# Kernel tuning notes

Measured on AMD Instinct MI355X. Metric: run time of the kernel, lower is better.

## Reference

```python
"""One inference step of a hybrid decoder trunk (1 layer) for a prompt group and a sample group
sharing the same weights.

Layer (pre-RMSNorm, plain residual adds):
  xn = RMSNorm(h)
  z  = xn @ w_in  (single combined projection; columns partitioned among head groups)
      [ q (8x128) | k (8x128) | v (8x128) | g (1024) | u (1024) | vg (1024) ]
  retention head group (8 heads): rotary q/k, multi-scale decay gamma_h = 1 - 2^(-5-h),
      chunkwise-recurrent form (chunk 128), per-head RMS group norm, swish(g) gate -> 1024 ch
  chunk spatial-gating head group (8 groups x 128 ch): u*(W_s[g] vn + b[g]) inside 128-aligned chunks,
      W_s masked lower-triangular (diagonal included), vn = LayerNorm(gelu(vg)) -> 1024 ch
  h = h + concat(ret, gmlp) @ w_o
  ConvFFN: a = RMSNorm(h) @ w_up (2*D_FF), causal depthwise conv width 3 over positions,
      split -> silu(gate) * up -> @ w_down ; h = h + ffn
  per-layer embedding: h = h + (p[i] @ w_ple_proj) * sigmoid(RMSNorm(h) @ w_ple_gate)
Final RMSNorm.

Inputs:
  x_prompt (BATCH, SEQ, D_MODEL), x_sample (DEC_BATCH, DEC_SEQ, D_MODEL)
  p_prompt (DEPTH, BATCH, SEQ, 256), p_sample (DEPTH, DEC_BATCH, DEC_SEQ, 256)
  state_ret  (DEPTH, DEC_BATCH, RET_HEADS, RET_DK, RET_DV)  retention recurrent matrix state
  state_conv (DEPTH, DEC_BATCH, CONV_W-1, 2*D_FF)          last 2 up-projected rows of the ConvFFN
  weights with leading DEPTH axis, g_final (D_MODEL,)
Outputs (tuple):
  y_prompt          (BATCH, SEQ, D_MODEL)
  y_sample          (DEC_BATCH, DEC_SEQ, D_MODEL)
  ret_state_prompt  (DEPTH, BATCH, RET_HEADS, RET_DK, RET_DV)
  conv_state_prompt (DEPTH, BATCH, CONV_W-1, 2*D_FF)
  ret_state_sample  (DEPTH, DEC_BATCH, RET_HEADS, RET_DK, RET_DV)
  conv_state_sample (DEPTH, DEC_BATCH, CONV_W-1, 2*D_FF)
  gm_v_sample       (DEPTH, DEC_BATCH, DEC_SEQ, GM_WIDTH)  normalised v rows of the new chunk
"""
import math
import jax, jax.numpy as jnp
from jax import lax

D_MODEL = 2048
BATCH = 4
SEQ = 2048
DEPTH = 1
DEC_BATCH = 128
DEC_SEQ = 1
PAST_LEN = 16384

RET_HEADS = 8
RET_DK = 128
RET_DV = 128
RET_QK = RET_HEADS * RET_DK
RET_WIDTH = RET_HEADS * RET_DV
RET_CHUNK = 128
GM_GROUPS = 8
GM_GROUP_DIM = 128
GM_WIDTH = GM_GROUPS * GM_GROUP_DIM
GM_CHUNK = 128
MIX_WIDTH = RET_WIDTH + GM_WIDTH
IN_COLS = 2 * RET_QK + 2 * RET_WIDTH + 2 * GM_WIDTH
D_FF = 5632
CONV_W = 3
PLE_DIM = 256
ROPE_THETA = 10000.0
EPS = 1e-6


_SPLITS = [RET_QK, 2 * RET_QK, 2 * RET_QK + RET_WIDTH, 2 * RET_QK + 2 * RET_WIDTH,
           2 * RET_QK + 2 * RET_WIDTH + GM_WIDTH]


def _rmsnorm(x, g):
    x32 = x.astype(jnp.float32)
    y = x32 * lax.rsqrt(jnp.mean(x32 * x32, axis=-1, keepdims=True) + EPS)
    return (y * g.astype(jnp.float32)).astype(x.dtype)


def _layernorm(x, g, b):
    x32 = x.astype(jnp.float32)
    mu = jnp.mean(x32, axis=-1, keepdims=True)
    xc = x32 - mu
    y = xc * lax.rsqrt(jnp.mean(xc * xc, axis=-1, keepdims=True) + EPS)
    return (y * g.astype(jnp.float32) + b.astype(jnp.float32)).astype(x.dtype)


def _rope(x, pos):
    dh = x.shape[-1]
    half = dh // 2
    inv = ROPE_THETA ** (-jnp.arange(0, dh, 2, dtype=jnp.float32) / dh)
    ang = pos.astype(jnp.float32)[:, None] * inv[None, :]
    cos = jnp.cos(ang)[None, :, None, :]
    sin = jnp.sin(ang)[None, :, None, :]
    x1, x2 = x[..., :half], x[..., half:]
    return jnp.concatenate([x1 * cos - x2 * sin, x2 * cos + x1 * sin], axis=-1)


def _ret_chunk_len(L):
    if L % RET_CHUNK == 0:
        return RET_CHUNK
    if L < RET_CHUNK:
        return L
    return math.gcd(L, RET_CHUNK)


def _retention(q, k, v, S0):
    """Chunkwise-recurrent retention, exactly equal to S_t = gamma S_{t-1} + k_t v_t^T, o_t = q_t S_t.
    q, k: (B, L, H, DK) f32; v: (B, L, H, DV) f32; S0: (B, H, DK, DV) f32."""
    B, L, H, _ = q.shape
    c = _ret_chunk_len(L)
    n = L // c
    log_g = jnp.log1p(-jnp.exp2(-5.0 - jnp.arange(H, dtype=jnp.float32)))
    idx = jnp.arange(c, dtype=jnp.float32)
    diff = idx[:, None] - idx[None, :]
    dmask = jnp.where(diff >= 0, jnp.exp(log_g[:, None, None] * jnp.maximum(diff, 0.0)), 0.0)
    q_dec = jnp.exp(log_g[:, None] * (idx + 1.0))[..., None]
    k_dec = jnp.exp(log_g[:, None] * (c - 1.0 - idx))[..., None]
    c_dec = jnp.exp(log_g * c)[:, None, None]

    def to_chunks(t):
        return t.reshape(B, n, c, H, t.shape[-1]).transpose(1, 0, 3, 2, 4)

    def step(S, xs):
        qc, kc, vc = xs
        sc = jnp.einsum('bhid,bhjd->bhij', qc, kc) * dmask
        o = (jnp.einsum('bhij,bhje->bhie', sc, vc)
             + jnp.einsum('bhid,bhde->bhie', qc * q_dec, S))
        S = S * c_dec + jnp.einsum('bhjd,bhje->bhde', kc * k_dec, vc)
        return S, o

    S, o = lax.scan(step, S0, (to_chunks(q), to_chunks(k), to_chunks(v)))
    o = o.transpose(1, 0, 3, 2, 4).reshape(B, L, H, -1)
    return o, S


def _chunk_spatial(vn, ws, bs):
    """Per-group causal position mixing inside 128-aligned chunks.
    vn: (B, L, GM_WIDTH); ws: (G, C, C); bs: (G, C). Position within chunk = t mod C."""
    B, L, C = vn.shape
    c = L if L <= GM_CHUNK else GM_CHUNK
    Lp = -(-L // c) * c
    if Lp != L:
        vn = jnp.pad(vn, ((0, 0), (0, Lp - L), (0, 0)))
    n = Lp // c
    vr = vn.reshape(B, n, c, GM_GROUPS, GM_GROUP_DIM)
    mask = jnp.tril(jnp.ones((c, c), dtype=bool))
    wm = jnp.where(mask[None], ws[:, :c, :c], 0.0).astype(vn.dtype)
    out = jnp.einsum('gts,bnsgd->bntgd', wm, vr) + bs[:, :c].T.astype(vn.dtype)[None, None, :, :, None]
    return out.reshape(B, Lp, C)[:, :L]


def _layer(h, p, pos, S0, conv_buf, g_attn, w_in, gm_ln_g, gm_ln_b, gm_ws, gm_bs, w_o,
           g_ffn, w_up, conv_w, conv_b, w_down, g_ple, w_ple_gate, w_ple_proj):
    B, L, _ = h.shape
    dt = h.dtype
    xn = _rmsnorm(h, g_attn)
    z = xn @ w_in
    q, k, v, g, u, vg = jnp.split(z, _SPLITS, axis=-1)
    q = _rope(q.reshape(B, L, RET_HEADS, RET_DK).astype(jnp.float32), pos)
    k = _rope(k.reshape(B, L, RET_HEADS, RET_DK).astype(jnp.float32), pos) * (RET_DK ** -0.5)
    v = v.reshape(B, L, RET_HEADS, RET_DV).astype(jnp.float32)
    o, S_new = _retention(q, k, v, S0.astype(jnp.float32))
    o = o * lax.rsqrt(jnp.mean(o * o, axis=-1, keepdims=True) + EPS)
    ret_out = o.reshape(B, L, RET_WIDTH).astype(dt) * jax.nn.silu(g)
    u = jax.nn.gelu(u)
    vn = _layernorm(jax.nn.gelu(vg), gm_ln_g, gm_ln_b)
    gm_out = u * _chunk_spatial(vn, gm_ws, gm_bs)
    h = h + jnp.concatenate([ret_out, gm_out], axis=-1) @ w_o
    a = _rmsnorm(h, g_ffn) @ w_up
    a_ext = jnp.concatenate([conv_buf.astype(dt), a], axis=1)
    ac = (a_ext[:, 0:L] * conv_w[0] + a_ext[:, 1:L + 1] * conv_w[1]
          + a_ext[:, 2:L + 2] * conv_w[2] + conv_b)
    gate, up = jnp.split(ac, 2, axis=-1)
    h = h + (jax.nn.silu(gate) * up) @ w_down
    conv_new = a_ext[:, -(CONV_W - 1):]
    h = h + (p.astype(dt) @ w_ple_proj) * jax.nn.sigmoid(_rmsnorm(h, g_ple) @ w_ple_gate)
    return h, S_new, conv_new, vn


def setup_inputs(seed: int = 0) -> dict:
    key = jax.random.key(seed)
    ks = jax.random.split(key, 24)
    f32 = jnp.float32
    nrm = lambda k, shp, s: jax.random.normal(k, shp, f32) * s
    return {
        "x_prompt": nrm(ks[0], (BATCH, SEQ, D_MODEL), 1.0),
        "x_sample": nrm(ks[1], (DEC_BATCH, DEC_SEQ, D_MODEL), 1.0),
        "p_prompt": nrm(ks[2], (DEPTH, BATCH, SEQ, PLE_DIM), 1.0),
        "p_sample": nrm(ks[3], (DEPTH, DEC_BATCH, DEC_SEQ, PLE_DIM), 1.0),
        "state_ret": nrm(ks[4], (DEPTH, DEC_BATCH, RET_HEADS, RET_DK, RET_DV), 0.3),
        "state_conv": nrm(ks[5], (DEPTH, DEC_BATCH, CONV_W - 1, 2 * D_FF), 1.0),
        "g_attn": 1.0 + nrm(ks[6], (DEPTH, D_MODEL), 0.02),
        "w_in": nrm(ks[7], (DEPTH, D_MODEL, IN_COLS), D_MODEL ** -0.5),
        "gm_ln_g": 1.0 + nrm(ks[8], (DEPTH, GM_WIDTH), 0.02),
        "gm_ln_b": nrm(ks[9], (DEPTH, GM_WIDTH), 0.02),
        "gm_ws": nrm(ks[10], (DEPTH, GM_GROUPS, GM_CHUNK, GM_CHUNK), GM_CHUNK ** -0.5),
        "gm_bs": 1.0 + nrm(ks[11], (DEPTH, GM_GROUPS, GM_CHUNK), 0.02),
        "w_o": nrm(ks[12], (DEPTH, MIX_WIDTH, D_MODEL), MIX_WIDTH ** -0.5),
        "g_ffn": 1.0 + nrm(ks[13], (DEPTH, D_MODEL), 0.02),
        "w_up": nrm(ks[14], (DEPTH, D_MODEL, 2 * D_FF), D_MODEL ** -0.5),
        "conv_w": nrm(ks[15], (DEPTH, CONV_W, 2 * D_FF), CONV_W ** -0.5),
        "conv_b": nrm(ks[16], (DEPTH, 2 * D_FF), 0.02),
        "w_down": nrm(ks[17], (DEPTH, D_FF, D_MODEL), D_FF ** -0.5),
        "g_ple": 1.0 + nrm(ks[18], (DEPTH, D_MODEL), 0.02),
        "w_ple_gate": nrm(ks[19], (DEPTH, D_MODEL, D_MODEL), D_MODEL ** -0.5),
        "w_ple_proj": nrm(ks[20], (DEPTH, PLE_DIM, D_MODEL), PLE_DIM ** -0.5),
        "g_final": 1.0 + nrm(ks[21], (D_MODEL,), 0.02),
    }


def reference(x_prompt, x_sample, p_prompt, p_sample, state_ret, state_conv,
              g_attn, w_in, gm_ln_g, gm_ln_b, gm_ws, gm_bs, w_o, g_ffn, w_up, conv_w, conv_b,
              w_down, g_ple, w_ple_gate, w_ple_proj, g_final):
    Bp, Lp, _ = x_prompt.shape
    Bs, Ls, _ = x_sample.shape
    pos_p = jnp.arange(Lp, dtype=jnp.int32)
    pos_s = PAST_LEN + jnp.arange(Ls, dtype=jnp.int32)
    hp, hs = x_prompt, x_sample
    ret_p, conv_p, ret_s, conv_s, gmv_s = [], [], [], [], []
    for i in range(DEPTH):
        w = (g_attn[i], w_in[i], gm_ln_g[i], gm_ln_b[i], gm_ws[i], gm_bs[i], w_o[i],
             g_ffn[i], w_up[i], conv_w[i], conv_b[i], w_down[i], g_ple[i], w_ple_gate[i], w_ple_proj[i])
        S0p = jnp.zeros((Bp, RET_HEADS, RET_DK, RET_DV), jnp.float32)
        cb0p = jnp.zeros((Bp, CONV_W - 1, 2 * D_FF), x_prompt.dtype)
        hp, Sp, cp, _ = _layer(hp, p_prompt[i], pos_p, S0p, cb0p, *w)
        hs, Ss, cs, vs = _layer(hs, p_sample[i], pos_s, state_ret[i], state_conv[i], *w)
        ret_p.append(Sp.astype(state_ret.dtype))
        conv_p.append(cp.astype(state_conv.dtype))
        ret_s.append(Ss.astype(state_ret.dtype))
        conv_s.append(cs.astype(state_conv.dtype))
        gmv_s.append(vs)
    y_prompt = _rmsnorm(hp, g_final)
    y_sample = _rmsnorm(hs, g_final)
    return (y_prompt, y_sample, jnp.stack(ret_p), jnp.stack(conv_p),
            jnp.stack(ret_s), jnp.stack(conv_s), jnp.stack(gmv_s))
```

## Files before the change

### kernel.hip

```cpp
#include <hip/hip_runtime.h>
#include <hip/hip_cooperative_groups.h>
#include <cstdio>
#include <cstdint>
#include <cmath>
namespace cg = cooperative_groups;

#ifndef MK_N_LAUNCHES
#define MK_N_LAUNCHES 1
#endif

namespace pg8 {
#define PG8_LAS __attribute__((address_space(3)))
typedef unsigned short bf16_t;
typedef short bf16x8 __attribute__((ext_vector_type(8)));
typedef float f32x4 __attribute__((ext_vector_type(4)));
typedef unsigned u32x4 __attribute__((ext_vector_type(4)));
constexpr int BM = 256, BK = 64, HALF = 128, HTB = HALF * BK * 2  , STAGE_BYTES = 8 * HTB, NXCD = 8, WGM = 8;

__host__ __device__ __forceinline__ int lds_byte(int r, int c) { const int st = (r >> 4) * 2 + (c >> 5), rr = r & 15, cc = c & 31, ob = rr * 64 + cc * 2; return st * 1024 + (ob ^ (((ob >> 9) & 1) << 5)); }
__host__ __device__ __forceinline__ void stage_rc(int b, int& R, int& C) { const int st = b / 1024, sb = b % 1024, swz = sb ^ (((sb >> 9) & 1) << 5); R = (st >> 1) * 16 + swz / 64; C = (st & 1) * 32 + (swz % 64) / 2; }
__host__ __device__ __forceinline__ int perm32(int rho) { const int n = rho >> 4, i = rho & 15; return 8 * (i >> 2) + 4 * n + (i & 3); }

struct Unit { int pm, pn; };
struct Gemm { const bf16_t* A; const bf16_t* Bt; int M, N, K; };

struct StaticOrder {
    int nM, nN, nwg, G, c;
    __host__ __device__ void init(int M, int N, int G_, int c_) { nM = M / BM; nN = N / BM; nwg = nM * nN; G = G_; c = c_; }
    __host__ __device__ bool next(int i, Unit& u) const {
        const long L = (long)i * G + c; if (L >= nwg) return false;
        int wgid = (int)L; { const int q = nwg / NXCD, r = nwg % NXCD, xcd = wgid % NXCD, off = wgid / NXCD; wgid = (xcd < r ? xcd * (q + 1) : r * (q + 1) + (xcd - r) * q) + off; }
        const int nig = WGM * nN, gid = wgid / nig, fm = gid * WGM, gsz = (nM - fm) < WGM ? (nM - fm) : WGM;
        u.pm = fm + ((wgid % nig) % gsz); u.pn = (wgid % nig) / gsz; return true;
    }
    __device__ __forceinline__ void a_ready(const Unit&) const {}
    __device__ __forceinline__ void done(const Unit&) const {}
};

__device__ __forceinline__ unsigned cvt_pk_bf16(float lo, float hi) { unsigned r; asm volatile("v_cvt_pk_bf16_f32 %0, %1, %2" : "=v"(r) : "v"(lo), "v"(hi)); return r; }
typedef float f32x2 __attribute__((ext_vector_type(2)));

template <class Epi, class Sched, bool ALIGN_EPI = false, bool SP2 = false>
__device__ __forceinline__ void gemm_phase(PG8_LAS unsigned char* lds, const Gemm g, const Sched& S, const Epi& E) {
    const int tid = threadIdx.x, wid = __builtin_amdgcn_readfirstlane(tid >> 6), lane = tid & 63, wr = wid >> 2, wc = wid & 3, fr = lane & 15, fq = lane >> 4;
    const int K = g.K, nt = K / BK;
    unsigned voffA[2], voffB[2];
#pragma unroll
    for (int i = 0; i < 2; ++i) { int R, C; stage_rc(tid * 16 + i * 8192, R, C); const int Rb = Epi::PERM ? ((R & ~31) + perm32(R & 31)) : R;
        voffA[i] = (unsigned)(R * K + C) * 2u; voffB[i] = (unsigned)(Rb * K + C) * 2u; }
    const size_t kstep = (size_t)(BK * 2);
    const size_t hstep = (size_t)HALF * K * 2;
    const size_t tstep = 2 * hstep;
    const unsigned ldsw = (unsigned)wid * 1024u;
    const int aoff = lds_byte(wr * 64 + fr, fq * 8), boff = lds_byte(wc * 32 + fr, fq * 8);
#define PG8_SA(b, h) (((b) * 2 + (h)) * HTB)
#define PG8_SB(b, h) ((4 + (b) * 2 + (h)) * HTB)
#define PG8_STAGE(bufoff, gbase, voff) do { _Pragma("unroll") for (int _i = 0; _i < 2; ++_i) \
        __builtin_amdgcn_global_load_lds((const unsigned*)((const char*)(gbase) + (voff)[_i]), (PG8_LAS unsigned*)(lds + (bufoff) + ldsw + _i * 8192), 16, 0, 0); } while (0)
#define PG8_LDA(dst, b, h) do { _Pragma("unroll") for (int m = 0; m < 4; ++m) _Pragma("unroll") for (int k = 0; k < 2; ++k) dst[m][k] = *(const PG8_LAS bf16x8*)(lds + PG8_SA(b, h) + aoff + m * 2048 + k * 1024); } while (0)
#define PG8_LDB(dst, b, h) do { _Pragma("unroll") for (int n = 0; n < 2; ++n) _Pragma("unroll") for (int k = 0; k < 2; ++k) dst[n][k] = *(const PG8_LAS bf16x8*)(lds + PG8_SB(b, h) + boff + n * 2048 + k * 1024); } while (0)
#define PG8_MMA(ai, bj, At, Bt) do { __builtin_amdgcn_s_setprio(1); _Pragma("unroll") for (int m = 0; m < 4; ++m) _Pragma("unroll") for (int n = 0; n < 2; ++n) _Pragma("unroll") for (int k = 0; k < 2; ++k) \
        acc[ai][bj][m][n] = __builtin_amdgcn_mfma_f32_16x16x32_bf16(Bt[n][k], At[m][k], acc[ai][bj][m][n], 0, 0, 0); __builtin_amdgcn_s_setprio(0); } while (0)
#define PG8_WAIT_V(n) asm volatile("s_waitcnt vmcnt(" #n ")" ::: "memory")
#define PG8_WAIT_L(n) asm volatile("s_waitcnt lgkmcnt(" #n ")" ::: "memory")
#define PG8_BAR __builtin_amdgcn_s_barrier()
#define PG8_SCHED __builtin_amdgcn_sched_barrier(0)
    Unit cur, nxt; int ui = 0;
    if (!S.next(0, cur)) return;
    f32x4 acc[2][2][4][2];
#pragma unroll
    for (int a = 0; a < 2; ++a)
#pragma unroll
        for (int b = 0; b < 2; ++b)
#pragma unroll
            for (int m = 0; m < 4; ++m)
#pragma unroll
                for (int n = 0; n < 2; ++n) acc[a][b][m][n] = (f32x4){0.f, 0.f, 0.f, 0.f};
    bf16x8 At[4][2], B0[2][2], B1[2][2];
    const char* cA = (const char*)g.A + (size_t)cur.pm * tstep; const char* cB = (const char*)g.Bt + (size_t)cur.pn * tstep;
    S.a_ready(cur);
    if constexpr (SP2) {
        PG8_STAGE(PG8_SB(0, 0), cB, voffB); PG8_STAGE(PG8_SB(0, 1), cB + hstep, voffB); PG8_STAGE(PG8_SA(0, 0), cA, voffA); PG8_STAGE(PG8_SA(0, 1), cA + hstep, voffA);
        if (wr == 1) PG8_BAR;
        PG8_WAIT_V(2); PG8_BAR;
        PG8_STAGE(PG8_SB(1, 0), cB + kstep, voffB); PG8_STAGE(PG8_SA(1, 0), cA + kstep, voffA); PG8_STAGE(PG8_SB(1, 1), cB + hstep + kstep, voffB);
        PG8_WAIT_V(6); PG8_BAR;
    } else {
        PG8_STAGE(PG8_SB(0, 0), cB, voffB); PG8_STAGE(PG8_SA(0, 0), cA, voffA); PG8_STAGE(PG8_SB(0, 1), cB + hstep, voffB); PG8_STAGE(PG8_SA(0, 1), cA + hstep, voffA);
        if (wr == 1) PG8_BAR;
        PG8_WAIT_V(4); PG8_BAR;
        PG8_STAGE(PG8_SB(1, 0), cB + kstep, voffB); PG8_STAGE(PG8_SA(1, 0), cA + kstep, voffA); PG8_STAGE(PG8_SB(1, 1), cB + hstep + kstep, voffB);
        PG8_WAIT_V(6); PG8_BAR;
    }
    for (;;) {
        const bool has_next = S.next(ui + 1, nxt);
        const char* nA = has_next ? (const char*)g.A + (size_t)nxt.pm * tstep : cA; const char* nB = has_next ? (const char*)g.Bt + (size_t)nxt.pn * tstep : cB;
        for (int t = 0; t < nt; t += 2) {
            const bool last = (t == nt - 2);
            const char* a1 = cA + (size_t)(t + 1) * kstep;
            const char* a2 = last ? nA : cA + (size_t)(t + 2) * kstep; const char* b2 = last ? nB : cB + (size_t)(t + 2) * kstep;
            const char* a3 = a2 + kstep; const char* b3 = b2 + kstep;
            if (last && has_next) S.a_ready(nxt);
            if constexpr (SP2) {
            PG8_LDB(B0, 0, 0); PG8_LDB(B1, 0, 1); PG8_SCHED; PG8_LDA(At, 0, 0); PG8_STAGE(PG8_SA(1, 1), a1 + hstep, voffA);
            PG8_WAIT_V(8); PG8_WAIT_L(0); PG8_BAR; PG8_MMA(0, 0, At, B0); PG8_MMA(0, 1, At, B1); PG8_BAR; PG8_SCHED;
            PG8_LDA(At, 0, 1); PG8_STAGE(PG8_SB(0, 0), b2, voffB); PG8_STAGE(PG8_SB(0, 1), b2 + hstep, voffB); PG8_STAGE(PG8_SA(0, 0), a2, voffA);
            PG8_WAIT_V(8); PG8_WAIT_L(0); PG8_BAR; PG8_MMA(1, 0, At, B0); PG8_MMA(1, 1, At, B1); PG8_BAR; PG8_SCHED;
            PG8_LDB(B0, 1, 0); PG8_LDB(B1, 1, 1); PG8_SCHED; PG8_LDA(At, 1, 0); PG8_STAGE(PG8_SA(0, 1), a2 + hstep, voffA);
            PG8_WAIT_V(8); PG8_WAIT_L(0); PG8_BAR; PG8_MMA(0, 0, At, B0); PG8_MMA(0, 1, At, B1); PG8_BAR; PG8_SCHED;
            PG8_LDA(At, 1, 1); PG8_STAGE(PG8_SB(1, 0), b3, voffB); PG8_STAGE(PG8_SB(1, 1), b3 + hstep, voffB); PG8_STAGE(PG8_SA(1, 0), a3, voffA);
            PG8_WAIT_V(8); PG8_WAIT_L(0); PG8_BAR; PG8_MMA(1, 0, At, B0); PG8_MMA(1, 1, At, B1); PG8_BAR; PG8_SCHED;
            } else {
            PG8_LDB(B0, 0, 0); PG8_SCHED; PG8_LDA(At, 0, 0); PG8_STAGE(PG8_SA(1, 1), a1 + hstep, voffA);
            PG8_WAIT_L(8); PG8_BAR; PG8_WAIT_L(0); PG8_MMA(0, 0, At, B0); PG8_BAR; PG8_SCHED;
            PG8_LDB(B1, 0, 1); PG8_STAGE(PG8_SB(0, 0), b2, voffB);
            PG8_BAR; PG8_WAIT_L(0); PG8_MMA(0, 1, At, B1); PG8_BAR;
            PG8_LDA(At, 0, 1); PG8_STAGE(PG8_SA(0, 0), a2, voffA);
            PG8_BAR; PG8_WAIT_L(0); PG8_MMA(1, 0, At, B0); PG8_BAR; PG8_SCHED;
            PG8_STAGE(PG8_SB(0, 1), b2 + hstep, voffB);
            PG8_WAIT_V(6); PG8_BAR; PG8_MMA(1, 1, At, B1); PG8_BAR;
            PG8_LDB(B0, 1, 0); PG8_SCHED; PG8_LDA(At, 1, 0); PG8_STAGE(PG8_SA(0, 1), a2 + hstep, voffA);
            PG8_WAIT_L(8); PG8_BAR; PG8_WAIT_L(0); PG8_MMA(0, 0, At, B0); PG8_BAR; PG8_SCHED;
            PG8_LDB(B1, 1, 1); PG8_STAGE(PG8_SB(1, 0), b3, voffB);
            PG8_BAR; PG8_WAIT_L(0); PG8_MMA(0, 1, At, B1); PG8_BAR;
            PG8_LDA(At, 1, 1); PG8_STAGE(PG8_SA(1, 0), a3, voffA);
            PG8_BAR; PG8_WAIT_L(0); PG8_MMA(1, 0, At, B0); PG8_BAR; PG8_SCHED;
            PG8_STAGE(PG8_SB(1, 1), b3 + hstep, voffB);
            PG8_WAIT_V(6); PG8_BAR; PG8_MMA(1, 1, At, B1); PG8_BAR;
            }
        }
        if constexpr (ALIGN_EPI) { if (wr == 0) PG8_BAR; }
        if constexpr (!Epi::AFTER_DRAIN) { E(acc, cur, wr, wc, fr, fq); S.done(cur); }
        if (!has_next) break;
#pragma unroll
        for (int a = 0; a < 2; ++a)
#pragma unroll
            for (int b = 0; b < 2; ++b)
#pragma unroll
                for (int m = 0; m < 4; ++m)
#pragma unroll
                    for (int n = 0; n < 2; ++n) acc[a][b][m][n] = (f32x4){0.f, 0.f, 0.f, 0.f};
        cur = nxt; cA = nA; cB = nB; ++ui;
        if constexpr (ALIGN_EPI) { if (wr == 1) PG8_BAR; }
    }
    PG8_WAIT_V(0);
    if constexpr (!ALIGN_EPI) { if (wr == 0) PG8_BAR; }
    PG8_BAR;
    if constexpr (Epi::AFTER_DRAIN) { E.fused(acc, cur, wr, wc, fr, fq, lds, wid, lane); S.done(cur); }
#undef PG8_SA
#undef PG8_SB
#undef PG8_STAGE
#undef PG8_LDA
#undef PG8_LDB
#undef PG8_MMA
#undef PG8_WAIT_V
#undef PG8_WAIT_L
#undef PG8_BAR
#undef PG8_SCHED
}
}

#define GAS __attribute__((address_space(1)))
#define LAS __attribute__((address_space(3)))
typedef unsigned short bf16;
typedef unsigned v4u __attribute__((ext_vector_type(4)));
typedef unsigned v2u __attribute__((ext_vector_type(2)));
typedef float f32x4 __attribute__((ext_vector_type(4)));
typedef float f32x2 __attribute__((ext_vector_type(2)));
typedef short bf16x8 __attribute__((ext_vector_type(8)));
#define XB_TMO      128
#define XB_XCNT(j)  (256  + 64 * (j))
#define XB_XSUB(j)  (1280 + 64 * (j))
#define XB_XGEN(j)  (2304 + 64 * (j))
#define XB_TOP      3328
#define XB_TOPGEN   3392
#define XCD_BAR_WORDS 3456
#define XB_SPIN_CAP (1u << 18)

__device__ __forceinline__ unsigned xb_ld(unsigned* p)              { return __hip_atomic_load(p, __ATOMIC_RELAXED, __HIP_MEMORY_SCOPE_AGENT); }
__device__ __forceinline__ unsigned xb_add(unsigned* p, unsigned v) { return __hip_atomic_fetch_add(p, v, __ATOMIC_RELAXED, __HIP_MEMORY_SCOPE_AGENT); }
__device__ __forceinline__ unsigned xb_xcc_id() { return (unsigned)__builtin_amdgcn_s_getreg((3 << 11) | 20) & 0xFu; }
#define XB_SPIN(cond, bar) do { unsigned _sp = 0; while (cond) { __builtin_amdgcn_s_sleep(1); \
    if ((++_sp & 255u) == 0u) { if (xb_ld(&(bar)[XB_TMO])) break; if (_sp > XB_SPIN_CAP) { atomicAdd(&(bar)[XB_TMO], 1u); break; } } } } while (0)

struct XcdBarrier {
    unsigned* bar; unsigned x;
    volatile LAS unsigned* st;
};

__device__ __forceinline__ XcdBarrier xcd_barrier_post(unsigned* bar, volatile LAS unsigned* st) {
    XcdBarrier b; b.bar = bar; b.x = xb_xcc_id(); b.st = st;
    if (threadIdx.x == 0) (void)xb_add(&bar[XB_XCNT(b.x)], 1u);
    return b;
}
__device__ __forceinline__ void xcd_barrier_complete(unsigned* bar, unsigned x, unsigned& nloc, unsigned& nx) {
    const unsigned G = gridDim.x * gridDim.y * gridDim.z;
    unsigned sum, cnt, mine, sp = 0u;
    for (;;) {
        sum = 0u; cnt = 0u; mine = 0u;
#pragma unroll
        for (unsigned j = 0; j < 16; ++j) { const unsigned c = xb_ld(&bar[XB_XCNT(j)]); sum += c; cnt += (c > 0u) ? 1u : 0u; mine = (j == x) ? c : mine; }
        if (sum == G) break;
        __builtin_amdgcn_s_sleep(1);
        if ((++sp & 255u) == 0u) { if (xb_ld(&bar[XB_TMO])) break; if (sp > XB_SPIN_CAP) { atomicAdd(&bar[XB_TMO], 1u); break; } }
    }
    nloc = mine > 0u ? mine : 1u; nx = cnt > 0u ? cnt : 1u;
}

__device__ __forceinline__ void xcd_barrier(const XcdBarrier& b) {
    asm volatile("s_waitcnt vmcnt(0)" ::: "memory");
    __syncthreads();
    if (threadIdx.x == 0) {
        unsigned* bar = b.bar;
        __builtin_amdgcn_s_waitcnt(0);
        unsigned nloc = b.st[0], nx = b.st[1];
        if (nloc == 0u) { xcd_barrier_complete(bar, b.x, nloc, nx); b.st[0] = nloc; b.st[1] = nx; }
        const unsigned old = xb_add(&bar[XB_XSUB(b.x)], 1u);
        const unsigned gen = old / nloc;
        if (old + 1u == (gen + 1u) * nloc) {
            __builtin_amdgcn_fence(__ATOMIC_RELEASE, "agent");
            asm volatile("s_waitcnt vmcnt(0)" ::: "memory");
            const unsigned og = xb_add(&bar[XB_TOP], 1u);
            const unsigned tg = og / nx;
            if (og + 1u == (tg + 1u) * nx) xb_add(&bar[XB_TOPGEN], 1u);
            else XB_SPIN(xb_ld(&bar[XB_TOPGEN]) == tg, bar);
            __builtin_amdgcn_fence(__ATOMIC_ACQUIRE, "agent");
            xb_add(&bar[XB_XGEN(b.x)], 1u);
            asm volatile("s_waitcnt vmcnt(0)" ::: "memory");
        } else {
            XB_SPIN(xb_ld(&bar[XB_XGEN(b.x)]) == gen, bar);
            __builtin_amdgcn_fence(__ATOMIC_ACQUIRE, "agent");
            asm volatile("s_waitcnt vmcnt(0)" ::: "memory");
        }
    }
    __syncthreads();
}

constexpr int MP = 8192, MS = 128, MT = MP + MS, D = 2048, NIN = 6144, NUP = 11264, DFF = 5632, PLE = 256, SEQ = 2048, NH = 8;
constexpr float EPS = 1e-6f;
constexpr int NPHASE = 10;
constexpr size_t MiB = 1u << 20;
constexpr size_t WS_BAR = 0, BAR_BYTES = 16384;
constexpr size_t WS_SS1 = 64 * 1024, WS_SS2 = 128 * 1024, WS_SS3 = 192 * 1024, WS_STATS = 256 * 1024;
constexpr size_t WS_ROPE = 1 * MiB, WS_ROPES = 2 * MiB;
constexpr size_t WS_WIN = 4 * MiB, WS_WO = 28 * MiB, WS_WUP = 36 * MiB, WS_WDN = 80 * MiB, WS_WG = 102 * MiB, WS_WP = 110 * MiB;
constexpr size_t WS_AB = 112 * MiB, WS_PB = 145 * MiB, WS_MIX = 150 * MiB, WS_Z = 183 * MiB, WS_ACT = 183 * MiB, WS_KV = 281 * MiB, WS_PP = 281 * MiB;
constexpr size_t WS_RAW = 313 * MiB, WS_AS = 335 * MiB, WS_END = 346 * MiB;
static_assert(WS_AB + (size_t)MT * D * 2 <= WS_PB && WS_PB + (size_t)MT * PLE * 2 <= WS_MIX && WS_MIX + (size_t)MT * D * 2 <= WS_Z, "ws map 1");
static_assert(WS_Z + (size_t)MT * NIN * 2 <= WS_KV && WS_ACT + (size_t)MT * DFF * 2 <= WS_KV && WS_KV + (size_t)512 * 16384 * 4 <= WS_RAW, "ws map 2");
static_assert(WS_RAW + (size_t)128 * 4 * NUP * 4 <= WS_AS && WS_AS + (size_t)MS * NUP * 4 <= WS_END && WS_PP + (size_t)MT * D * 4 <= WS_END, "ws map 3");
constexpr size_t O_RETP = 17039360, O_CONVP = 17563648, O_RETS = 17653760, O_CONVS = 34430976, O_GMV = 37314560, O_END = 37445632;
constexpr int LDS_BYTES = 147456, MISC_OFF = LDS_BYTES - 256;
constexpr int LDP = 136;
constexpr int TILE_B = 128 * LDP * 2;

struct Params { const float* in[22]; float* out; unsigned char* ws; float log2g[8]; float invf[64]; int ph_lo, ph_hi, use_cg, pad; };

#define LDS_WAIT() asm volatile("s_waitcnt lgkmcnt(0)" ::: "memory")
__device__ __forceinline__ float lo16(unsigned u) { return __uint_as_float(u << 16); }
__device__ __forceinline__ float hi16(unsigned u) { return __uint_as_float(u & 0xffff0000u); }
__device__ __forceinline__ float bf2f(bf16 b) { return __uint_as_float((unsigned)b << 16); }
__device__ __forceinline__ unsigned pk2(float lo, float hi) { return pg8::cvt_pk_bf16(lo, hi); }
__device__ __forceinline__ bf16 f2bf(float f) { return (bf16)(pg8::cvt_pk_bf16(f, 0.f) & 0xffffu); }
__device__ __forceinline__ float sigmoid_(float x) { return __builtin_amdgcn_rcpf(1.0f + __builtin_amdgcn_exp2f(-1.44269504089f * x)); }
__device__ __forceinline__ float silu_(float x) { return x * sigmoid_(x); }
__device__ __forceinline__ float gelu_(float x) { return x * sigmoid_(1.5957691216f * (x + 0.044715f * x * x * x)); }
__device__ __forceinline__ float wave_sum(float v) {
#pragma unroll
    for (int o = 1; o < 64; o <<= 1) v += __shfl_xor(v, o);
    return v;
}
__device__ __forceinline__ void atomic_addf(float* p, float v) { (void)__hip_atomic_fetch_add(p, v, __ATOMIC_RELAXED, __HIP_MEMORY_SCOPE_AGENT); }
template <int CTRL> __device__ __forceinline__ float dppf(float x) { return __int_as_float(__builtin_amdgcn_update_dpp(0, __float_as_int(x), CTRL, 0xf, 0xf, false)); }

using pg8::Unit;
struct EpiZ {
    static constexpr bool PERM = true, AFTER_DRAIN = false;
    bf16* Z;
    __device__ __forceinline__ void operator()(const f32x4 (&acc)[2][2][4][2], const Unit& u, int wr, int wc, int fr, int fq) const {
        const int row0 = u.pm * 256 + wr * 64 + fr, col0 = u.pn * 256 + wc * 32 + 8 * fq;
        const int mode = u.pn < 12 ? 0 : (u.pn < 16 ? 1 : 2);
#pragma unroll
        for (int ai = 0; ai < 2; ++ai)
#pragma unroll
            for (int m = 0; m < 4; ++m) { bf16* rowp = Z + (size_t)(row0 + ai * 128 + m * 16) * NIN + col0;
#pragma unroll
                for (int bj = 0; bj < 2; ++bj) { f32x4 v0 = acc[ai][bj][m][0], v1 = acc[ai][bj][m][1];
                    if (mode == 1) {
#pragma unroll
                        for (int j = 0; j < 4; ++j) { v0[j] = silu_(v0[j]); v1[j] = silu_(v1[j]); } }
                    else if (mode == 2) {
#pragma unroll
                        for (int j = 0; j < 4; ++j) { v0[j] = gelu_(v0[j]); v1[j] = gelu_(v1[j]); } }
                    v4u w; w.x = pk2(v0[0], v0[1]); w.y = pk2(v0[2], v0[3]); w.z = pk2(v1[0], v1[1]); w.w = pk2(v1[2], v1[3]);
                    *(v4u*)(rowp + bj * 128) = w; } }
    }
};
struct EpiRes {
    static constexpr bool PERM = false, AFTER_DRAIN = false;
    const float* base; float* out; bf16* hb; float* ss;
    __device__ __forceinline__ void operator()(const f32x4 (&acc)[2][2][4][2], const Unit& u, int wr, int wc, int fr, int fq) const {
        const int row0 = u.pm * 256 + wr * 64 + fr, col0 = u.pn * 256 + wc * 32 + 4 * fq;
#pragma unroll
        for (int ai = 0; ai < 2; ++ai)
#pragma unroll
            for (int m = 0; m < 4; ++m) { const int row = row0 + ai * 128 + m * 16; const size_t off = (size_t)row * D + col0; float s = 0.f;
#pragma unroll
                for (int bj = 0; bj < 2; ++bj)
#pragma unroll
                    for (int n = 0; n < 2; ++n) { const f32x4 o = *(const f32x4*)(base + off + bj * 128 + n * 16) + acc[ai][bj][m][n];
                        *(f32x4*)(out + off + bj * 128 + n * 16) = o; v2u w; w.x = pk2(o[0], o[1]); w.y = pk2(o[2], o[3]); *(v2u*)(hb + off + bj * 128 + n * 16) = w;
                        s += (o[0] * o[0] + o[1] * o[1]) + (o[2] * o[2] + o[3] * o[3]); }
                s += __shfl_xor(s, 16); s += __shfl_xor(s, 32);
                if (fq == 0) atomic_addf(ss + row, s);
                asm volatile("" ::: "memory"); }
    }
};
struct EpiPP {
    static constexpr bool PERM = false, AFTER_DRAIN = false;
    float* pp;
    __device__ __forceinline__ void operator()(const f32x4 (&acc)[2][2][4][2], const Unit& u, int wr, int wc, int fr, int fq) const {
        const int row0 = u.pm * 256 + wr * 64 + fr, col0 = u.pn * 256 + wc * 32 + 4 * fq;
#pragma unroll
        for (int ai = 0; ai < 2; ++ai)
#pragma unroll
            for (int m = 0; m < 4; ++m) { float* rowp = pp + (size_t)(row0 + ai * 128 + m * 16) * D + col0;
#pragma unroll
                for (int bj = 0; bj < 2; ++bj)
#pragma unroll
                    for (int n = 0; n < 2; ++n) *(f32x4*)(rowp + bj * 128 + n * 16) = acc[ai][bj][m][n]; }
    }
};
struct EpiGate {
    static constexpr bool PERM = false, AFTER_DRAIN = false;
    const float* pp; float* h; const float* ss2; float* ss3;
    __device__ __forceinline__ void operator()(const f32x4 (&acc)[2][2][4][2], const Unit& u, int wr, int wc, int fr, int fq) const {
        const int row0 = u.pm * 256 + wr * 64 + fr, col0 = u.pn * 256 + wc * 32 + 4 * fq;
#pragma unroll
        for (int ai = 0; ai < 2; ++ai)
#pragma unroll
            for (int m = 0; m < 4; ++m) { const int row = row0 + ai * 128 + m * 16; const size_t off = (size_t)row * D + col0; float s = 0.f;
                const float r2 = __builtin_amdgcn_rsqf(ss2[row] * (1.0f / D) + EPS);
#pragma unroll
                for (int bj = 0; bj < 2; ++bj)
#pragma unroll
                    for (int n = 0; n < 2; ++n) { const f32x4 hv = *(const f32x4*)(h + off + bj * 128 + n * 16), pv = *(const f32x4*)(pp + off + bj * 128 + n * 16); const f32x4 a = acc[ai][bj][m][n]; f32x4 o;
#pragma unroll
                        for (int j = 0; j < 4; ++j) o[j] = hv[j] + pv[j] * sigmoid_(r2 * a[j]);
                        *(f32x4*)(h + off + bj * 128 + n * 16) = o; s += (o[0] * o[0] + o[1] * o[1]) + (o[2] * o[2] + o[3] * o[3]); asm volatile("" ::: "memory"); }
                s += __shfl_xor(s, 16); s += __shfl_xor(s, 32);
                if (fq == 0) atomic_addf(ss3 + row, s);
                asm volatile("" ::: "memory"); }
    }
};
struct EpiUp {
    static constexpr bool PERM = false, AFTER_DRAIN = false;
    bf16* act; float* raw; const float* ss1; const float* cw; const float* cb;
    __device__ __forceinline__ void operator()(const f32x4 (&acc)[2][2][4][2], const Unit& u, int wr, int wc, int fr, int fq) const {
        const int row0 = u.pm * 256 + wr * 64 + fr;
        float rs[2][4];
#pragma unroll
        for (int ai = 0; ai < 2; ++ai)
#pragma unroll
            for (int m = 0; m < 4; ++m) rs[ai][m] = __builtin_amdgcn_rsqf(ss1[row0 + ai * 128 + m * 16] * (1.0f / D) + EPS);
#pragma unroll
        for (int n = 0; n < 2; ++n) {
            const int cg_ = u.pn * 128 + wc * 32 + 16 * n + 4 * fq;
            const f32x4 w0g = *(const f32x4*)(cw + cg_), w1g = *(const f32x4*)(cw + NUP + cg_), w2g = *(const f32x4*)(cw + 2 * NUP + cg_), bg = *(const f32x4*)(cb + cg_);
            const f32x4 w0u = *(const f32x4*)(cw + DFF + cg_), w1u = *(const f32x4*)(cw + NUP + DFF + cg_), w2u = *(const f32x4*)(cw + 2 * NUP + DFF + cg_), bu = *(const f32x4*)(cb + DFF + cg_);
#pragma unroll
            for (int ai = 0; ai < 2; ++ai) {
                f32x4 pg = {0.f, 0.f, 0.f, 0.f}, pu = {0.f, 0.f, 0.f, 0.f};
#pragma unroll
                for (int m = 0; m < 4; ++m) {
                    const int row = row0 + ai * 128 + m * 16;
                    const f32x4 g = acc[ai][0][m][n] * rs[ai][m], up = acc[ai][1][m][n] * rs[ai][m];
                    if (m == 0 && fr < 2) { float* rp = raw + ((size_t)(row >> 6) * 4 + 2 + fr) * NUP + cg_; *(f32x4*)rp = g; *(f32x4*)(rp + DFF) = up; }
                    if (m == 3 && fr >= 14) { float* rp = raw + ((size_t)(row >> 6) * 4 + (fr - 14)) * NUP + cg_; *(f32x4*)rp = g; *(f32x4*)(rp + DFF) = up; }
                    f32x4 o;
#pragma unroll
                    for (int j = 0; j < 4; ++j) {
                        const float g1 = dppf<0x121>(fr == 15 ? pg[j] : g[j]), g2 = dppf<0x122>(fr >= 14 ? pg[j] : g[j]);
                        const float u1 = dppf<0x121>(fr == 15 ? pu[j] : up[j]), u2 = dppf<0x122>(fr >= 14 ? pu[j] : up[j]);
                        const float ag = w0g[j] * g2 + w1g[j] * g1 + w2g[j] * g[j] + bg[j];
                        const float au = w0u[j] * u2 + w1u[j] * u1 + w2u[j] * up[j] + bu[j];
                        o[j] = silu_(ag) * au; }
                    v2u w; w.x = pk2(o[0], o[1]); w.y = pk2(o[2], o[3]);
                    *(v2u*)(act + (size_t)row * DFF + cg_) = w;
                    pg = g; pu = up; } } }
    }
};

template <int RT, class F>
__device__ __forceinline__ void skinny_gemm(LAS unsigned char* lds, const bf16* A, const bf16* Bt, int N, int K, int u0, int ustride, const F& f) {
    const int tid = threadIdx.x, lane = tid & 63, w = tid >> 6, fr = lane & 15, fq = lane >> 4;
    constexpr int nrb = 8 / RT, ROWS = 16 * RT;
    const int nunits = nrb * (N / 32), kw = K / 8;
    LAS float* red = (LAS float*)lds;
    for (int u = u0; u < nunits; u += ustride) {
        const int rb = u % nrb, cb = u / nrb, row0 = rb * ROWS, col0 = cb * 32;
        f32x4 acc[RT][2];
#pragma unroll
        for (int rt = 0; rt < RT; ++rt) { acc[rt][0] = (f32x4){0.f, 0.f, 0.f, 0.f}; acc[rt][1] = (f32x4){0.f, 0.f, 0.f, 0.f}; }
        const bf16* ap = A + (size_t)(row0 + fr) * K + w * kw + 8 * fq;
        const bf16* bp = Bt + (size_t)(col0 + fr) * K + w * kw + 8 * fq;
#pragma unroll 2
        for (int k = 0; k < kw; k += 32) {
            const bf16x8 b0 = *(const bf16x8*)(bp + k), b1 = *(const bf16x8*)(bp + (size_t)16 * K + k);
#pragma unroll
            for (int rt = 0; rt < RT; ++rt) { const bf16x8 av = *(const bf16x8*)(ap + (size_t)rt * 16 * K + k);
                acc[rt][0] = __builtin_amdgcn_mfma_f32_16x16x32_bf16(b0, av, acc[rt][0], 0, 0, 0);
                acc[rt][1] = __builtin_amdgcn_mfma_f32_16x16x32_bf16(b1, av, acc[rt][1], 0, 0, 0); }
        }
#pragma unroll
        for (int rt = 0; rt < RT; ++rt)
#pragma unroll
            for (int ct = 0; ct < 2; ++ct) *(LAS f32x4*)(red + (w * ROWS + 16 * rt + fr) * 32 + 16 * ct + 4 * fq) = acc[rt][ct];
        __syncthreads();
#pragma unroll
        for (int it = 0; it < RT; ++it) { const int e = tid + 512 * it, r = e >> 5, c = e & 31; float v = 0.f;
#pragma unroll
            for (int ww = 0; ww < 8; ++ww) v += red[(ww * ROWS + r) * 32 + c];
            f(row0 + r, col0 + c, v); }
        __syncthreads();
    }
}
__device__ __forceinline__ float half_wave_sum(float v) {
#pragma unroll
    for (int o = 1; o < 32; o <<= 1) v += __shfl_xor(v, o);
    return v;
}

__device__ __forceinline__ void transpose_item(const float* W, int K, int N, const float* g, bf16* WT, bool upmap, LAS float* scr, int item, int lane) {
    const int nblk = N / 64, kb = item / nblk, nb = item % nblk, k0 = 64 * kb, n0 = 64 * nb;
    const float* src = W + (size_t)k0 * N + n0 + lane;
#pragma unroll
    for (int h = 0; h < 2; ++h) {
        float v[32];
#pragma unroll
        for (int i = 0; i < 32; ++i) v[i] = src[(size_t)(32 * h + i) * N];
#pragma unroll
        for (int i = 0; i < 32; ++i) { float x = v[i]; if (g) x *= g[k0 + 32 * h + i]; scr[(32 * h + i) * 65 + lane] = x; }
    }
    LDS_WAIT(); asm volatile("" ::: "memory");
    const int c = lane & 7;
#pragma unroll
    for (int j = 0; j < 8; ++j) { const int n = (lane >> 3) + 8 * j; const LAS float* s = scr + (8 * c) * 65 + n;
        v4u o; o.x = pk2(s[0 * 65], s[1 * 65]); o.y = pk2(s[2 * 65], s[3 * 65]); o.z = pk2(s[4 * 65], s[5 * 65]); o.w = pk2(s[6 * 65], s[7 * 65]);
        int R = n0 + n; if (upmap) { const int half = R >= DFF ? 1 : 0, jj = R - half * DFF; R = 256 * (jj >> 7) + 128 * half + (jj & 127); }
        *(v4u*)(WT + (size_t)R * K + k0 + 8 * c) = o; }
    LDS_WAIT(); asm volatile("" ::: "memory");
}
__device__ __forceinline__ void rms_row_to_bf16(const float* xrow, bf16* orow, int lane) {
    const f32x4* xr = (const f32x4*)xrow + lane;
    f32x4 v[8]; float s = 0.f;
#pragma unroll
    for (int j = 0; j < 8; ++j) { v[j] = xr[64 * j]; s += (v[j][0] * v[j][0] + v[j][1] * v[j][1]) + (v[j][2] * v[j][2] + v[j][3] * v[j][3]); }
    const float r = __builtin_amdgcn_rsqf(wave_sum(s) * (1.0f / D) + EPS);
    v2u* o8 = (v2u*)orow + lane;
#pragma unroll
    for (int j = 0; j < 8; ++j) { v2u w; w.x = pk2(v[j][0] * r, v[j][1] * r); w.y = pk2(v[j][2] * r, v[j][3] * r); o8[64 * j] = w; }
}

__device__ __forceinline__ void mm128(f32x4 (&acc)[8], const LAS bf16* A, const LAS bf16* B, int wave, int fr, int fq) {
#pragma unroll
    for (int ks = 0; ks < 4; ++ks) {
        const bf16x8 a = *(const LAS bf16x8*)(A + (16 * wave + fr) * LDP + 32 * ks + 8 * fq);
#pragma unroll
        for (int ct = 0; ct < 8; ++ct) { const bf16x8 b = *(const LAS bf16x8*)(B + (16 * ct + fr) * LDP + 32 * ks + 8 * fq);
            acc[ct] = __builtin_amdgcn_mfma_f32_16x16x32_bf16(b, a, acc[ct], 0, 0, 0); }
    }
}
template <bool TRANS, bool DEC>
__device__ __forceinline__ void stage_rope(LAS bf16* dst, const bf16* zb, const float* rope, float scale, float l2g, int tid) {
#pragma unroll
    for (int it = 0; it < 2; ++it) { const int idx = tid + 512 * it, j = idx >> 3, d8 = idx & 7;
        const v4u x1 = *(const v4u*)(zb + (size_t)j * NIN + 8 * d8), x2 = *(const v4u*)(zb + (size_t)j * NIN + 64 + 8 * d8);
        const f32x4* rp = (const f32x4*)(rope + (size_t)(j * 64 + 8 * d8) * 2);
        float sc = scale; if (DEC) sc *= __builtin_amdgcn_exp2f(l2g * (float)(127 - j));
        float o1[8], o2[8];
#pragma unroll
        for (int p = 0; p < 4; ++p) { const f32x4 cs = rp[p]; const float a0 = lo16(x1[p]), a1 = hi16(x1[p]), b0 = lo16(x2[p]), b1 = hi16(x2[p]);
            o1[2 * p] = (a0 * cs[0] - b0 * cs[1]) * sc; o2[2 * p] = (b0 * cs[0] + a0 * cs[1]) * sc;
            o1[2 * p + 1] = (a1 * cs[2] - b1 * cs[3]) * sc; o2[2 * p + 1] = (b1 * cs[2] + a1 * cs[3]) * sc; }
        if (!TRANS) { v4u w1, w2;
#pragma unroll
            for (int p = 0; p < 4; ++p) { w1[p] = pk2(o1[2 * p], o1[2 * p + 1]); w2[p] = pk2(o2[2 * p], o2[2 * p + 1]); }
            *(LAS v4u*)(dst + j * LDP + 8 * d8) = w1; *(LAS v4u*)(dst + j * LDP + 64 + 8 * d8) = w2; }
        else {
#pragma unroll
            for (int i = 0; i < 8; ++i) { dst[(8 * d8 + i) * LDP + j] = f2bf(o1[i]); dst[(64 + 8 * d8 + i) * LDP + j] = f2bf(o2[i]); } }
    }
}
__device__ __forceinline__ void stage_T(LAS bf16* dst, const bf16* zb, int tid) {
#pragma unroll
    for (int it = 0; it < 4; ++it) { const int idx = tid + 512 * it, j = idx >> 4, c8 = idx & 15;
        const v4u x = *(const v4u*)(zb + (size_t)j * NIN + 8 * c8);
#pragma unroll
        for (int p = 0; p < 4; ++p) { dst[(8 * c8 + 2 * p) * LDP + j] = (bf16)(x[p] & 0xffffu); dst[(8 * c8 + 2 * p + 1) * LDP + j] = (bf16)(x[p] >> 16); } }
}

__global__ void __launch_bounds__(512, 2) mk_fwd(Params a) {
    extern __shared__ __attribute__((aligned(16))) unsigned char lds_raw[];
    LAS unsigned char* lds = (LAS unsigned char*)lds_raw;
    const int tid = threadIdx.x, lane = tid & 63, wave = __builtin_amdgcn_readfirstlane(tid >> 6), fr = lane & 15, fq = lane >> 4;
    const int G = gridDim.x, blk = blockIdx.x;
    const int gw = blk * 8 + wave, NGW = G * 8;
    const int gt = blk * 512 + tid, NGT = G * 512;
    unsigned char* ws = a.ws;
    const float* x_p = a.in[0]; const float* x_s = a.in[1]; const float* p_p = a.in[2]; const float* p_s = a.in[3];
    const float* state_ret = a.in[4]; const float* state_conv = a.in[5];
    const float* gm_ln_g = a.in[8]; const float* gm_ln_b = a.in[9]; const float* gm_ws = a.in[10]; const float* gm_bs = a.in[11];
    const float* conv_w = a.in[15]; const float* conv_b = a.in[16]; const float* g_final = a.in[21];
    float* out = a.out;
    float* SS1 = (float*)(ws + WS_SS1); float* SS2 = (float*)(ws + WS_SS2); float* SS3 = (float*)(ws + WS_SS3); float* STATS = (float*)(ws + WS_STATS);
    float* ROPE = (float*)(ws + WS_ROPE); float* ROPES = (float*)(ws + WS_ROPES);
    bf16* Win_t = (bf16*)(ws + WS_WIN); bf16* Wo_t = (bf16*)(ws + WS_WO); bf16* Wup_t = (bf16*)(ws + WS_WUP); bf16* Wdn_t = (bf16*)(ws + WS_WDN); bf16* Wg_t = (bf16*)(ws + WS_WG); bf16* Wp_t = (bf16*)(ws + WS_WP);
    bf16* AB = (bf16*)(ws + WS_AB); bf16* PB = (bf16*)(ws + WS_PB); bf16* MIX = (bf16*)(ws + WS_MIX); bf16* Z = (bf16*)(ws + WS_Z); bf16* ACT = (bf16*)(ws + WS_ACT);
    float* KV = (float*)(ws + WS_KV); float* PP = (float*)(ws + WS_PP); float* RAW = (float*)(ws + WS_RAW); float* AS = (float*)(ws + WS_AS);

    volatile LAS unsigned* MISC = (volatile LAS unsigned*)(lds + MISC_OFF);
    if (tid < 64) MISC[tid] = 0u;
    __syncthreads();
    XcdBarrier bar; bar.bar = (unsigned*)(ws + WS_BAR); bar.x = 0; bar.st = nullptr;
    if (MK_N_LAUNCHES == 1) bar = xcd_barrier_post((unsigned*)(ws + WS_BAR), MISC + 8);
    const int lo = a.ph_lo, hi = a.ph_hi;
#ifndef PHMASK
#define PHMASK 0xffff
#endif
#define IN(k) (((PHMASK >> (k)) & 1) && lo <= (k) && (k) < hi)
#define SEAM(k) do { if (IN(k) && IN((k) + 1)) { if (a.use_cg) cg::this_grid().sync(); else xcd_barrier(bar); } } while (0)

    if (IN(0)) {
        LAS float* scr = (LAS float*)(lds + wave * 16640);
        constexpr int I_IN = (D / 64) * (NIN / 64), I_O = (D / 64) * (D / 64), I_UP = (D / 64) * (NUP / 64), I_DN = (DFF / 64) * (D / 64), I_G = I_O, I_P = (PLE / 64) * (D / 64);
        constexpr int NITEMS = I_IN + I_O + I_UP + I_DN + I_G + I_P;
        for (int it = gw; it < NITEMS; it += NGW) {
            int r = it;
            if (r < I_UP) { transpose_item(a.in[14], D, NUP, a.in[13], Wup_t, true, scr, r, lane); continue; } r -= I_UP;
            if (r < I_IN) { transpose_item(a.in[7], D, NIN, a.in[6], Win_t, false, scr, r, lane); continue; } r -= I_IN;
            if (r < I_DN) { transpose_item(a.in[17], DFF, D, nullptr, Wdn_t, false, scr, r, lane); continue; } r -= I_DN;
            if (r < I_O) { transpose_item(a.in[12], D, D, nullptr, Wo_t, false, scr, r, lane); continue; } r -= I_O;
            if (r < I_G) { transpose_item(a.in[19], D, D, a.in[18], Wg_t, false, scr, r, lane); continue; } r -= I_G;
            transpose_item(a.in[20], PLE, D, nullptr, Wp_t, false, scr, r, lane);
        }
        for (int m = gw; m < MT; m += NGW) rms_row_to_bf16(m < MP ? x_p + (size_t)m * D : x_s + (size_t)(m - MP) * D, AB + (size_t)m * D, lane);
        for (int i = gt; i < MT * PLE / 4; i += NGT) { const f32x4 v = i < MP * PLE / 4 ? ((const f32x4*)p_p)[i] : ((const f32x4*)p_s)[i - MP * PLE / 4]; v2u w; w.x = pk2(v[0], v[1]); w.y = pk2(v[2], v[3]); ((v2u*)PB)[i] = w; }
        for (int i = gt; i < SEQ * 64 + 64; i += NGT) { const int pos = i < SEQ * 64 ? (i >> 6) : 16384, fi = i & 63;
            const float ang = (float)pos * a.invf[fi]; double t = (double)ang * 0.15915494309189535; t -= __builtin_rint(t); const float rev = (float)t;
            float* dst = i < SEQ * 64 ? ROPE + 2 * (size_t)i : ROPES + 2 * fi; dst[0] = __builtin_amdgcn_cosf(rev); dst[1] = __builtin_amdgcn_sinf(rev); }
        for (int i = gt; i < MT; i += NGT) { SS1[i] = 0.f; SS2[i] = 0.f; SS3[i] = 0.f; }
    }
    SEAM(0);

    if (IN(1)) {
        { pg8::Gemm g{AB, Win_t, MP, NIN, D}; pg8::StaticOrder S; S.init(MP, NIN, G, blk); EpiZ E{Z};
          pg8::gemm_phase<EpiZ, pg8::StaticOrder, true, true>(lds, g, S, E); }
        auto f = [&](int s, int n, float v) { const float o = n < 3072 ? v : (n < 4096 ? silu_(v) : gelu_(v)); Z[(size_t)(MP + s) * NIN + n] = f2bf(o); };
        skinny_gemm<2>(lds, AB + (size_t)MP * D, Win_t, NIN, D, blk, G, f);
    }
    SEAM(1);

    if (IN(2)) {
        { LAS float* qs = (LAS float*)lds; LAS float* ks = qs + 128; LAS float* vs = ks + 128; LAS float* red = vs + 128;
          for (int u = blk; u < MS * NH; u += G) { const int s = u >> 3, h = u & 7; const bf16* zr = Z + (size_t)(MP + s) * NIN;
            if (tid < 64) { const float c = ROPES[2 * tid], sn = ROPES[2 * tid + 1];
                const float q1 = bf2f(zr[128 * h + tid]), q2 = bf2f(zr[128 * h + 64 + tid]), k1 = bf2f(zr[1024 + 128 * h + tid]), k2 = bf2f(zr[1024 + 128 * h + 64 + tid]);
                qs[tid] = q1 * c - q2 * sn; qs[tid + 64] = q2 * c + q1 * sn; ks[tid] = (k1 * c - k2 * sn) * 0.08838834764831845f; ks[tid + 64] = (k2 * c + k1 * sn) * 0.08838834764831845f; }
            else if (tid < 192) vs[tid - 64] = bf2f(zr[2048 + 128 * h + tid - 64]);
            __syncthreads();
            const int e4 = tid & 31, dg = tid >> 5; const float gamma = 1.0f - __builtin_amdgcn_exp2f((float)(-5 - h));
            const f32x4 vv = *(const LAS f32x4*)(vs + 4 * e4); f32x4 o = {0.f, 0.f, 0.f, 0.f};
            const float* S0 = state_ret + (size_t)u * 16384 + 4 * e4; float* S1 = out + O_RETS + (size_t)u * 16384 + 4 * e4;
            f32x4 s0[8];
#pragma unroll
            for (int i = 0; i < 8; ++i) s0[i] = *(const f32x4*)(S0 + (dg + 16 * i) * 128);
#pragma unroll
            for (int i = 0; i < 8; ++i) { const int d = dg + 16 * i; const f32x4 sn = s0[i] * gamma + vv * ks[d]; *(f32x4*)(S1 + d * 128) = sn; o += sn * qs[d]; }
            *(LAS f32x4*)(red + dg * 128 + 4 * e4) = o;
            __syncthreads();
            if (tid < 64) { float o0 = 0.f, o1 = 0.f;
#pragma unroll
                for (int i = 0; i < 16; ++i) { o0 += red[i * 128 + 2 * tid]; o1 += red[i * 128 + 2 * tid + 1]; }
                const float r = __builtin_amdgcn_rsqf(wave_sum(o0 * o0 + o1 * o1) * (1.0f / 128.0f) + EPS);
                const unsigned gg = *(const unsigned*)(zr + 3072 + 128 * h + 2 * tid);
                *(unsigned*)(MIX + (size_t)(MP + s) * D + 128 * h + 2 * tid) = pk2(o0 * r * lo16(gg), o1 * r * hi16(gg)); }
            __syncthreads(); } }
        { LAS bf16* Kt = (LAS bf16*)lds; LAS bf16* Vt = (LAS bf16*)(lds + TILE_B);
          for (int u = blk; u < 512; u += G) { const int b = u >> 7, h = (u >> 4) & 7, c = u & 15; const size_t R0 = (size_t)b * SEQ + 128 * c;
            stage_rope<true, true>(Kt, Z + R0 * NIN + 1024 + 128 * h, ROPE + (size_t)(128 * c) * 128, 0.08838834764831845f, a.log2g[h], tid);
            stage_T(Vt, Z + R0 * NIN + 2048 + 128 * h, tid);
            __syncthreads();
            f32x4 acc[8];
#pragma unroll
            for (int ct = 0; ct < 8; ++ct) acc[ct] = (f32x4){0.f, 0.f, 0.f, 0.f};
            mm128(acc, Kt, Vt, wave, fr, fq);
            float* kv = KV + (size_t)u * 16384 + (16 * wave + fr) * 128 + 4 * fq;
#pragma unroll
            for (int ct = 0; ct < 8; ++ct) *(f32x4*)(kv + 16 * ct) = acc[ct];
            __syncthreads(); } }
        for (int row = gw; row < MT; row += NGW) { const bf16* p = Z + (size_t)row * NIN + 5120 + 16 * lane; const v4u x0 = *(const v4u*)p, x1 = *(const v4u*)(p + 8);
            float v[16];
#pragma unroll
            for (int j = 0; j < 4; ++j) { v[2 * j] = lo16(x0[j]); v[2 * j + 1] = hi16(x0[j]); v[8 + 2 * j] = lo16(x1[j]); v[8 + 2 * j + 1] = hi16(x1[j]); }
            float s = 0.f;
#pragma unroll
            for (int j = 0; j < 16; ++j) s += v[j];
            const float mean = wave_sum(s) * (1.0f / 1024.0f); float q = 0.f;
#pragma unroll
            for (int j = 0; j < 16; ++j) { v[j] -= mean; q += v[j] * v[j]; }
            const float rstd = __builtin_amdgcn_rsqf(wave_sum(q) * (1.0f / 1024.0f) + EPS);
            if (row < MP) { if (lane == 0) { STATS[2 * row] = mean; STATS[2 * row + 1] = rstd; } }
            else { const int s_ = row - MP, c0 = 16 * lane, grp = lane >> 3; const float w00 = gm_ws[grp * 16384], b0 = gm_bs[grp * 128];
                const bf16* up = Z + (size_t)row * NIN + 4096 + c0; const v4u u0 = *(const v4u*)up, u1 = *(const v4u*)(up + 8);
                float uu[16];
#pragma unroll
                for (int j = 0; j < 4; ++j) { uu[2 * j] = lo16(u0[j]); uu[2 * j + 1] = hi16(u0[j]); uu[8 + 2 * j] = lo16(u1[j]); uu[8 + 2 * j + 1] = hi16(u1[j]); }
                float vn[16], mo[16];
#pragma unroll
                for (int j = 0; j < 16; ++j) { vn[j] = v[j] * rstd * gm_ln_g[c0 + j] + gm_ln_b[c0 + j]; mo[j] = uu[j] * (w00 * vn[j] + b0); }
                float* gv = out + O_GMV + (size_t)s_ * 1024 + c0;
#pragma unroll
                for (int j = 0; j < 4; ++j) *(f32x4*)(gv + 4 * j) = (f32x4){vn[4 * j], vn[4 * j + 1], vn[4 * j + 2], vn[4 * j + 3]};
                v4u w0, w1;
#pragma unroll
                for (int j = 0; j < 4; ++j) { w0[j] = pk2(mo[2 * j], mo[2 * j + 1]); w1[j] = pk2(mo[8 + 2 * j], mo[8 + 2 * j + 1]); }
                bf16* mp = MIX + (size_t)row * D + 1024 + c0; *(v4u*)mp = w0; *(v4u*)(mp + 8) = w1; } }
    }
    SEAM(2);

    if (IN(3)) {
        LAS bf16* T0 = (LAS bf16*)lds; LAS bf16* T1 = (LAS bf16*)(lds + TILE_B); LAS bf16* T2 = (LAS bf16*)(lds + 2 * TILE_B); LAS bf16* T3 = (LAS bf16*)(lds + 3 * TILE_B);
        for (int u = blk; u < 512; u += G) { const int b = u >> 7, h = (u >> 4) & 7, c = u & 15; const size_t R0 = (size_t)b * SEQ + 128 * c; const float l2g = a.log2g[h];
            stage_rope<false, false>(T0, Z + R0 * NIN + 128 * h, ROPE + (size_t)(128 * c) * 128, 1.0f, 0.f, tid);
            stage_rope<false, false>(T1, Z + R0 * NIN + 1024 + 128 * h, ROPE + (size_t)(128 * c) * 128, 0.08838834764831845f, 0.f, tid);
            stage_T(T2, Z + R0 * NIN + 2048 + 128 * h, tid);
            { const float Gc = __builtin_amdgcn_exp2f(l2g * 128.0f); const float* kvb = KV + (size_t)(u - c) * 16384;
              f32x4 sp[8];
#pragma unroll
              for (int i = 0; i < 8; ++i) sp[i] = (f32x4){0.f, 0.f, 0.f, 0.f};
              for (int j = 0; j < c; ++j) {
#pragma unroll
                  for (int i = 0; i < 8; ++i) sp[i] = sp[i] * Gc + *(const f32x4*)(kvb + (size_t)j * 16384 + 4 * (tid + 512 * i)); }
              if (c == 15) {
#pragma unroll
                  for (int i = 0; i < 8; ++i) *(f32x4*)(out + O_RETP + (size_t)(b * 8 + h) * 16384 + 4 * (tid + 512 * i)) = sp[i] * Gc + *(const f32x4*)(kvb + (size_t)15 * 16384 + 4 * (tid + 512 * i)); }
#pragma unroll
              for (int i = 0; i < 8; ++i) { const int ch = tid + 512 * i, d = ch >> 5, e4 = ch & 31;
#pragma unroll
                  for (int t = 0; t < 4; ++t) T3[(4 * e4 + t) * LDP + d] = f2bf(sp[i][t]); } }
            __syncthreads();
            f32x4 acc2[8], acc1[8];
#pragma unroll
            for (int ct = 0; ct < 8; ++ct) { acc2[ct] = (f32x4){0.f, 0.f, 0.f, 0.f}; acc1[ct] = (f32x4){0.f, 0.f, 0.f, 0.f}; }
            mm128(acc2, T0, T3, wave, fr, fq);
            mm128(acc1, T0, T1, wave, fr, fq);
            __syncthreads();
            const int i_ = 16 * wave + fr;
#pragma unroll
            for (int ct = 0; ct < 8; ++ct) { float sv[4];
#pragma unroll
                for (int t = 0; t < 4; ++t) { const int j = 16 * ct + 4 * fq + t; sv[t] = i_ >= j ? acc1[ct][t] * __builtin_amdgcn_exp2f(l2g * (float)(i_ - j)) : 0.f; }
                v2u w; w.x = pk2(sv[0], sv[1]); w.y = pk2(sv[2], sv[3]); *(LAS v2u*)(T1 + i_ * LDP + 16 * ct + 4 * fq) = w; }
            __syncthreads();
#pragma unroll
            for (int ct = 0; ct < 8; ++ct) acc1[ct] = (f32x4){0.f, 0.f, 0.f, 0.f};
            mm128(acc1, T1, T2, wave, fr, fq);
            const float qd = __builtin_amdgcn_exp2f(l2g * (float)(i_ + 1)); float ssq = 0.f;
#pragma unroll
            for (int ct = 0; ct < 8; ++ct) { acc1[ct] = acc1[ct] + acc2[ct] * qd; ssq += (acc1[ct][0] * acc1[ct][0] + acc1[ct][1] * acc1[ct][1]) + (acc1[ct][2] * acc1[ct][2] + acc1[ct][3] * acc1[ct][3]); }
            ssq += __shfl_xor(ssq, 16); ssq += __shfl_xor(ssq, 32);
            const float rn = __builtin_amdgcn_rsqf(ssq * (1.0f / 128.0f) + EPS);
            const bf16* gp = Z + (R0 + i_) * NIN + 3072 + 128 * h + 4 * fq; bf16* mp = MIX + (R0 + i_) * D + 128 * h + 4 * fq;
#pragma unroll
            for (int ct = 0; ct < 8; ++ct) { const v2u gg = *(const v2u*)(gp + 16 * ct); v2u w;
                w.x = pk2(acc1[ct][0] * rn * lo16(gg.x), acc1[ct][1] * rn * hi16(gg.x)); w.y = pk2(acc1[ct][2] * rn * lo16(gg.y), acc1[ct][3] * rn * hi16(gg.y)); *(v2u*)(mp + 16 * ct) = w; }
            __syncthreads(); }
        for (int u = blk; u < 512; u += G) { const int b = u >> 7, c = (u >> 3) & 15, grp = u & 7; const size_t R0 = (size_t)b * SEQ + 128 * c;
#pragma unroll
            for (int it = 0; it < 4; ++it) { const int idx = tid + 512 * it, t = idx >> 4, s8 = idx & 15; const float* wp = gm_ws + (size_t)grp * 16384 + t * 128 + 8 * s8;
                const f32x4 w0 = *(const f32x4*)wp, w1 = *(const f32x4*)(wp + 4); float wv[8] = {w0[0], w0[1], w0[2], w0[3], w1[0], w1[1], w1[2], w1[3]};
#pragma unroll
                for (int j = 0; j < 8; ++j) if (8 * s8 + j > t) wv[j] = 0.f;
                v4u w; w.x = pk2(wv[0], wv[1]); w.y = pk2(wv[2], wv[3]); w.z = pk2(wv[4], wv[5]); w.w = pk2(wv[6], wv[7]); *(LAS v4u*)(T0 + t * LDP + 8 * s8) = w; }
#pragma unroll
            for (int it = 0; it < 4; ++it) { const int idx = tid + 512 * it, s = idx >> 4, d8 = idx & 15; const v4u x = *(const v4u*)(Z + (R0 + s) * NIN + 5120 + 128 * grp + 8 * d8);
                const float mean = STATS[2 * (R0 + s)], rstd = STATS[2 * (R0 + s) + 1]; const float* lg = gm_ln_g + 128 * grp + 8 * d8; const float* lb = gm_ln_b + 128 * grp + 8 * d8;
#pragma unroll
                for (int p = 0; p < 4; ++p) { T1[(8 * d8 + 2 * p) * LDP + s] = f2bf((lo16(x[p]) - mean) * rstd * lg[2 * p] + lb[2 * p]); T1[(8 * d8 + 2 * p + 1) * LDP + s] = f2bf((hi16(x[p]) - mean) * rstd * lg[2 * p + 1] + lb[2 * p + 1]); } }
            __syncthreads();
            f32x4 acc[8];
#pragma unroll
            for (int ct = 0; ct < 8; ++ct) acc[ct] = (f32x4){0.f, 0.f, 0.f, 0.f};
            mm128(acc, T0, T1, wave, fr, fq);
            const int t_ = 16 * wave + fr; const float bsv = gm_bs[grp * 128 + t_];
            const bf16* up = Z + (R0 + t_) * NIN + 4096 + 128 * grp + 4 * fq; bf16* mp = MIX + (R0 + t_) * D + 1024 + 128 * grp + 4 * fq;
#pragma unroll
            for (int ct = 0; ct < 8; ++ct) { const v2u uu = *(const v2u*)(up + 16 * ct); v2u w;
                w.x = pk2((acc[ct][0] + bsv) * lo16(uu.x), (acc[ct][1] + bsv) * hi16(uu.x)); w.y = pk2((acc[ct][2] + bsv) * lo16(uu.y), (acc[ct][3] + bsv) * hi16(uu.y)); *(v2u*)(mp + 16 * ct) = w; }
            __syncthreads(); }
    }
    SEAM(3);

    if (IN(4)) {
        { pg8::Gemm g{MIX, Wo_t, MP, D, D}; pg8::StaticOrder S; S.init(MP, D, G, blk); EpiRes E{x_p, out, AB, SS1};
          pg8::gemm_phase<EpiRes, pg8::StaticOrder, true, true>(lds, g, S, E); }
        auto f = [&](int s, int n, float v) { const float o = x_s[(size_t)s * D + n] + v; out[(size_t)(MP + s) * D + n] = o; AB[(size_t)(MP + s) * D + n] = f2bf(o);
            const float q = half_wave_sum(o * o); if ((lane & 31) == 0) atomic_addf(SS1 + MP + s, q); };
        skinny_gemm<2>(lds, MIX + (size_t)MP * D, Wo_t, D, D, blk, G, f);
    }
    SEAM(4);

    if (IN(5)) {
        { pg8::Gemm g{AB, Wup_t, MP, NUP, D}; pg8::StaticOrder S; S.init(MP, NUP, G, blk); EpiUp E{ACT, RAW, SS1, conv_w, conv_b};
          pg8::gemm_phase<EpiUp, pg8::StaticOrder, true, true>(lds, g, S, E); }
        auto f = [&](int s, int n, float v) { const int within = n & 255, col = (within >> 7) * DFF + 128 * (n >> 8) + (within & 127);
            AS[(size_t)s * NUP + col] = v * __builtin_amdgcn_rsqf(SS1[MP + s] * (1.0f / D) + EPS); };
        if (blk >= 128) skinny_gemm<8>(lds, AB + (size_t)MP * D, Wup_t, NUP, D, blk - 128, 128, f);
    }
    SEAM(5);

    if (IN(6)) {
        for (int i = gt; i < 128 * 2 * (DFF / 4); i += NGT) { const int c4 = i % (DFF / 4), gr = i / (DFF / 4), rr = gr & 1, Gp = gr >> 1, c = 4 * c4; const bool first = (Gp & 31) == 0;
            const float* rg = RAW + (size_t)Gp * 4 * NUP; const float* rp = rg - 4 * NUP; const f32x4 z4 = {0.f, 0.f, 0.f, 0.f};
            f32x4 a0g, a0u, a1g, a1u, a2g, a2u;
            a0g = *(const f32x4*)(rg + (2 + rr) * NUP + c); a0u = *(const f32x4*)(rg + (2 + rr) * NUP + DFF + c);
            if (rr) { a1g = *(const f32x4*)(rg + 2 * NUP + c); a1u = *(const f32x4*)(rg + 2 * NUP + DFF + c); a2g = first ? z4 : *(const f32x4*)(rp + NUP + c); a2u = first ? z4 : *(const f32x4*)(rp + NUP + DFF + c); }
            else { a1g = first ? z4 : *(const f32x4*)(rp + NUP + c); a1u = first ? z4 : *(const f32x4*)(rp + NUP + DFF + c); a2g = first ? z4 : *(const f32x4*)(rp + c); a2u = first ? z4 : *(const f32x4*)(rp + DFF + c); }
            const f32x4 ag = *(const f32x4*)(conv_w + c) * a2g + *(const f32x4*)(conv_w + NUP + c) * a1g + *(const f32x4*)(conv_w + 2 * NUP + c) * a0g + *(const f32x4*)(conv_b + c);
            const f32x4 au = *(const f32x4*)(conv_w + DFF + c) * a2u + *(const f32x4*)(conv_w + NUP + DFF + c) * a1u + *(const f32x4*)(conv_w + 2 * NUP + DFF + c) * a0u + *(const f32x4*)(conv_b + DFF + c);
            v2u w; w.x = pk2(silu_(ag[0]) * au[0], silu_(ag[1]) * au[1]); w.y = pk2(silu_(ag[2]) * au[2], silu_(ag[3]) * au[3]);
            *(v2u*)(ACT + (size_t)(64 * Gp + rr) * DFF + c) = w; }
        for (int i = gt; i < MS * (DFF / 4); i += NGT) { const int c4 = i % (DFF / 4), s = i / (DFF / 4), c = 4 * c4;
            const float* sc0 = state_conv + (size_t)s * 2 * NUP; const float* sc1 = sc0 + NUP; const float* as = AS + (size_t)s * NUP;
            const f32x4 a0g = *(const f32x4*)(as + c), a0u = *(const f32x4*)(as + DFF + c), a1g = *(const f32x4*)(sc1 + c), a1u = *(const f32x4*)(sc1 + DFF + c), a2g = *(const f32x4*)(sc0 + c), a2u = *(const f32x4*)(sc0 + DFF + c);
            const f32x4 ag = *(const f32x4*)(conv_w + c) * a2g + *(const f32x4*)(conv_w + NUP + c) * a1g + *(const f32x4*)(conv_w + 2 * NUP + c) * a0g + *(const f32x4*)(conv_b + c);
            const f32x4 au = *(const f32x4*)(conv_w + DFF + c) * a2u + *(const f32x4*)(conv_w + NUP + DFF + c) * a1u + *(const f32x4*)(conv_w + 2 * NUP + DFF + c) * a0u + *(const f32x4*)(conv_b + DFF + c);
            v2u w; w.x = pk2(silu_(ag[0]) * au[0], silu_(ag[1]) * au[1]); w.y = pk2(silu_(ag[2]) * au[2], silu_(ag[3]) * au[3]);
            *(v2u*)(ACT + (size_t)(MP + s) * DFF + c) = w;
            float* cs = out + O_CONVS + (size_t)s * 2 * NUP; *(f32x4*)(cs + c) = a1g; *(f32x4*)(cs + DFF + c) = a1u; *(f32x4*)(cs + NUP + c) = a0g; *(f32x4*)(cs + NUP + DFF + c) = a0u; }
        for (int i = gt; i < 4 * 2 * (NUP / 4); i += NGT) { const int c4 = i % (NUP / 4), bk = i / (NUP / 4), b = bk >> 1, k = bk & 1;
            *(f32x4*)(out + O_CONVP + (size_t)bk * NUP + 4 * c4) = *(const f32x4*)(RAW + ((size_t)(32 * b + 31) * 4 + k) * NUP + 4 * c4); }
    }
    SEAM(6);

    if (IN(7)) {
        { pg8::Gemm g{ACT, Wdn_t, MP, D, DFF}; pg8::StaticOrder S; S.init(MP, D, G, blk); EpiRes E{out, out, AB, SS2};
          pg8::gemm_phase<EpiRes, pg8::StaticOrder, true, true>(lds, g, S, E); }
        auto f = [&](int s, int n, float v) { const size_t o_ = (size_t)(MP + s) * D + n; const float o = out[o_] + v; out[o_] = o; AB[o_] = f2bf(o);
            const float q = half_wave_sum(o * o); if ((lane & 31) == 0) atomic_addf(SS2 + MP + s, q); };
        skinny_gemm<2>(lds, ACT + (size_t)MP * DFF, Wdn_t, D, DFF, blk, G, f);
    }
    SEAM(7);

    if (IN(8)) {
#ifndef T_A
        { int Kp = PLE; asm volatile("" : "+s"(Kp));
          pg8::Gemm g{PB, Wp_t, MP, D, Kp}; pg8::StaticOrder S; S.init(MP, D, G, blk); EpiPP E{PP};
          pg8::gemm_phase<EpiPP, pg8::StaticOrder, true, true>(lds, g, S, E); }
#endif
#ifndef T_B
        { pg8::Gemm g{AB, Wg_t, MP, D, D}; pg8::StaticOrder S; S.init(MP, D, G, blk); EpiGate E{PP, out, SS2, SS3};
          pg8::gemm_phase<EpiGate, pg8::StaticOrder, true, true>(lds, g, S, E); }
#endif
#ifndef T_C
        auto f1 = [&](int s, int n, float v) { PP[(size_t)(MP + s) * D + n] = v; };
        skinny_gemm<2>(lds, PB + (size_t)MP * PLE, Wp_t, D, PLE, blk, G, f1);
#endif
#ifndef T_D
        auto f2 = [&](int s, int n, float v) { const size_t o_ = (size_t)(MP + s) * D + n; const float r2 = __builtin_amdgcn_rsqf(SS2[MP + s] * (1.0f / D) + EPS);
            const float o = out[o_] + PP[o_] * sigmoid_(r2 * v); out[o_] = o; const float q = half_wave_sum(o * o); if ((lane & 31) == 0) atomic_addf(SS3 + MP + s, q); };
        skinny_gemm<2>(lds, AB + (size_t)MP * D, Wg_t, D, D, blk, G, f2);
#endif
    }
    SEAM(8);

    if (IN(9)) {
        for (int m = gw; m < MT; m += NGW) { f32x4* hr = (f32x4*)(out + (size_t)m * D) + lane; const f32x4* gr = (const f32x4*)g_final + lane;
            const float r = __builtin_amdgcn_rsqf(SS3[m] * (1.0f / D) + EPS);
#pragma unroll
            for (int j = 0; j < 8; ++j) hr[64 * j] = hr[64 * j] * gr[64 * j] * r; }
    }
#undef IN
#undef SEAM
}

extern "C" void kernel_launch(void* const* d_in, const int* in_sizes, int n_in, void* d_out, int out_size, void* d_ws, size_t ws_size, hipStream_t stream) {
    static int grid = 0;
    if (grid == 0) {
        if (n_in != 22 || out_size != (int)O_END || ws_size < WS_END) { fprintf(stderr, "kernel_launch: unexpected shapes: n_in %d out %d ws %zu\n", n_in, out_size, ws_size); grid = -1; return; }
        int dev = 0, cus = 0, per_cu = 0;
        if (hipGetDevice(&dev) != hipSuccess || hipDeviceGetAttribute(&cus, hipDeviceAttributeMultiprocessorCount, dev) != hipSuccess) { grid = -1; return; }
        if (hipFuncSetAttribute((const void*)mk_fwd, hipFuncAttributeMaxDynamicSharedMemorySize, LDS_BYTES) != hipSuccess) { fprintf(stderr, "kernel_launch: hipFuncSetAttribute failed\n"); grid = -1; return; }
        if (hipOccupancyMaxActiveBlocksPerMultiprocessor(&per_cu, (const void*)mk_fwd, 512, LDS_BYTES) != hipSuccess || per_cu < 1) fprintf(stderr, "kernel_launch: occupancy query says %d\n", per_cu);
        (void)hipGetLastError();
        grid = cus;
        if (grid != 256) fprintf(stderr, "kernel_launch: %d CUs (built for 256)\n", grid);
    }
    if (grid < 0) return;
    if (hipMemsetAsync((char*)d_ws + WS_BAR, 0, BAR_BYTES, stream) != hipSuccess) { fprintf(stderr, "kernel_launch: memset failed\n"); return; }
    Params p{};
    for (int i = 0; i < 22; ++i) p.in[i] = (const float*)d_in[i];
    p.out = (float*)d_out; p.ws = (unsigned char*)d_ws;
    for (int h = 0; h < 8; ++h) p.log2g[h] = (float)std::log2(1.0 - std::exp2(-5.0 - (double)h));
    for (int i = 0; i < 64; ++i) p.invf[i] = powf(10000.0f, -(float)i / 64.0f);
    p.use_cg = 0; p.pad = 0;
#if MK_N_LAUNCHES == 1
    p.ph_lo = 0; p.ph_hi = NPHASE;
    void* args[] = {&p};
    hipError_t e = hipLaunchCooperativeKernel((const void*)mk_fwd, dim3(grid), dim3(512), args, LDS_BYTES, stream);
    if (e != hipSuccess) fprintf(stderr, "kernel_launch: cooperative launch failed: %s\n", hipGetErrorString(e));
#else
    for (int ph = 0; ph < NPHASE; ++ph) { p.ph_lo = ph; p.ph_hi = ph + 1; hipLaunchKernelGGL(mk_fwd, dim3(grid), dim3(512), LDS_BYTES, stream, p); }
#endif
}
```

Measured before the change: 1.301 ms.

## Batch loads ahead of compute across epilogues, retention and gating phases; store PLE projection as bf16

The residual and gate epilogues now issue all their global loads before the arithmetic and collect their row sums for one batch of atomics at the end. The PLE projection buffer is stored in bf16 instead of f32, which halves its write and read traffic but rounds the projected values. The retention decode state uses nontemporal loads and stores issued earlier. The K/V/gating staging in the prompt chunk phases is split into separate load and commit steps so global reads overlap, and the skinny GEMM loop is unrolled further. The LayerNorm statistics pass handles two rows per iteration, and a probe-only prelaunch path is added behind a macro.

```diff
diff --git a/kernel.hip b/kernel.hip
--- a/kernel.hip
+++ b/kernel.hip
@@ -301,56 +301,82 @@
     const float* base; float* out; bf16* hb; float* ss;
     __device__ __forceinline__ void operator()(const f32x4 (&acc)[2][2][4][2], const Unit& u, int wr, int wc, int fr, int fq) const {
         const int row0 = u.pm * 256 + wr * 64 + fr, col0 = u.pn * 256 + wc * 32 + 4 * fq;
-#pragma unroll
-        for (int ai = 0; ai < 2; ++ai)
-#pragma unroll
-            for (int m = 0; m < 4; ++m) { const int row = row0 + ai * 128 + m * 16; const size_t off = (size_t)row * D + col0; float s = 0.f;
+        float sacc[2][4];
+#pragma unroll
+        for (int ai = 0; ai < 2; ++ai) {
+            f32x4 bs[4][2][2];
+#pragma unroll
+            for (int m = 0; m < 4; ++m)
 #pragma unroll
                 for (int bj = 0; bj < 2; ++bj)
 #pragma unroll
-                    for (int n = 0; n < 2; ++n) { const f32x4 o = *(const f32x4*)(base + off + bj * 128 + n * 16) + acc[ai][bj][m][n];
+                    for (int n = 0; n < 2; ++n) bs[m][bj][n] = *(const f32x4*)(base + (size_t)(row0 + ai * 128 + m * 16) * D + col0 + bj * 128 + n * 16);
+#pragma unroll
+            for (int m = 0; m < 4; ++m) { const size_t off = (size_t)(row0 + ai * 128 + m * 16) * D + col0; float s = 0.f;
+#pragma unroll
+                for (int bj = 0; bj < 2; ++bj)
+#pragma unroll
+                    for (int n = 0; n < 2; ++n) { const f32x4 o = bs[m][bj][n] + acc[ai][bj][m][n];
                         *(f32x4*)(out + off + bj * 128 + n * 16) = o; v2u w; w.x = pk2(o[0], o[1]); w.y = pk2(o[2], o[3]); *(v2u*)(hb + off + bj * 128 + n * 16) = w;
                         s += (o[0] * o[0] + o[1] * o[1]) + (o[2] * o[2] + o[3] * o[3]); }
-                s += __shfl_xor(s, 16); s += __shfl_xor(s, 32);
-                if (fq == 0) atomic_addf(ss + row, s);
-                asm volatile("" ::: "memory"); }
+                s += __shfl_xor(s, 16); s += __shfl_xor(s, 32); sacc[ai][m] = s; }
+            asm volatile("" ::: "memory"); }
+        if (fq == 0) {
+#pragma unroll
+            for (int ai = 0; ai < 2; ++ai)
+#pragma unroll
+                for (int m = 0; m < 4; ++m) atomic_addf(ss + row0 + ai * 128 + m * 16, sacc[ai][m]); }
     }
 };
 struct EpiPP {
     static constexpr bool PERM = false, AFTER_DRAIN = false;
-    float* pp;
+    bf16* pp;
     __device__ __forceinline__ void operator()(const f32x4 (&acc)[2][2][4][2], const Unit& u, int wr, int wc, int fr, int fq) const {
         const int row0 = u.pm * 256 + wr * 64 + fr, col0 = u.pn * 256 + wc * 32 + 4 * fq;
 #pragma unroll
         for (int ai = 0; ai < 2; ++ai)
 #pragma unroll
-            for (int m = 0; m < 4; ++m) { float* rowp = pp + (size_t)(row0 + ai * 128 + m * 16) * D + col0;
+            for (int m = 0; m < 4; ++m) { bf16* rowp = pp + (size_t)(row0 + ai * 128 + m * 16) * D + col0;
 #pragma unroll
                 for (int bj = 0; bj < 2; ++bj)
 #pragma unroll
-                    for (int n = 0; n < 2; ++n) *(f32x4*)(rowp + bj * 128 + n * 16) = acc[ai][bj][m][n]; }
+                    for (int n = 0; n < 2; ++n) { const f32x4 v = acc[ai][bj][m][n]; v2u w; w.x = pk2(v[0], v[1]); w.y = pk2(v[2], v[3]); *(v2u*)(rowp + bj * 128 + n * 16) = w; } }
     }
 };
 struct EpiGate {
     static constexpr bool PERM = false, AFTER_DRAIN = false;
-    const float* pp; float* h; const float* ss2; float* ss3;
+    const bf16* pp; float* h; const float* ss2; float* ss3;
     __device__ __forceinline__ void operator()(const f32x4 (&acc)[2][2][4][2], const Unit& u, int wr, int wc, int fr, int fq) const {
         const int row0 = u.pm * 256 + wr * 64 + fr, col0 = u.pn * 256 + wc * 32 + 4 * fq;
+        float sacc[2][4];
 #pragma unroll
         for (int ai = 0; ai < 2; ++ai)
 #pragma unroll
-            for (int m = 0; m < 4; ++m) { const int row = row0 + ai * 128 + m * 16; const size_t off = (size_t)row * D + col0; float s = 0.f;
-                const float r2 = __builtin_amdgcn_rsqf(ss2[row] * (1.0f / D) + EPS);
-#pragma unroll
-                for (int bj = 0; bj < 2; ++bj)
-#pragma unroll
-                    for (int n = 0; n < 2; ++n) { const f32x4 hv = *(const f32x4*)(h + off + bj * 128 + n * 16), pv = *(const f32x4*)(pp + off + bj * 128 + n * 16); const f32x4 a = acc[ai][bj][m][n]; f32x4 o;
-#pragma unroll
-                        for (int j = 0; j < 4; ++j) o[j] = hv[j] + pv[j] * sigmoid_(r2 * a[j]);
-                        *(f32x4*)(h + off + bj * 128 + n * 16) = o; s += (o[0] * o[0] + o[1] * o[1]) + (o[2] * o[2] + o[3] * o[3]); asm volatile("" ::: "memory"); }
-                s += __shfl_xor(s, 16); s += __shfl_xor(s, 32);
-                if (fq == 0) atomic_addf(ss3 + row, s);
+            for (int mp = 0; mp < 2; ++mp) {
+                f32x4 hv[2][2][2]; v2u pw[2][2][2]; float r2[2];
+#pragma unroll
+                for (int mm = 0; mm < 2; ++mm) { const int row = row0 + ai * 128 + (2 * mp + mm) * 16; r2[mm] = ss2[row];
+#pragma unroll
+                    for (int bj = 0; bj < 2; ++bj)
+#pragma unroll
+                        for (int n = 0; n < 2; ++n) { hv[mm][bj][n] = *(const f32x4*)(h + (size_t)row * D + col0 + bj * 128 + n * 16); pw[mm][bj][n] = *(const v2u*)(pp + (size_t)row * D + col0 + bj * 128 + n * 16); } }
+#pragma unroll
+                for (int mm = 0; mm < 2; ++mm) { const int m = 2 * mp + mm; const size_t off = (size_t)(row0 + ai * 128 + m * 16) * D + col0; float s = 0.f;
+                    const float rr = __builtin_amdgcn_rsqf(r2[mm] * (1.0f / D) + EPS);
+#pragma unroll
+                    for (int bj = 0; bj < 2; ++bj)
+#pragma unroll
+                        for (int n = 0; n < 2; ++n) { const v2u p2 = pw[mm][bj][n]; const f32x4 pv = {lo16(p2.x), hi16(p2.x), lo16(p2.y), hi16(p2.y)}; const f32x4 a = acc[ai][bj][m][n]; f32x4 o;
+#pragma unroll
+                            for (int j = 0; j < 4; ++j) o[j] = hv[mm][bj][n][j] + pv[j] * sigmoid_(rr * a[j]);
+                            *(f32x4*)(h + off + bj * 128 + n * 16) = o; s += (o[0] * o[0] + o[1] * o[1]) + (o[2] * o[2] + o[3] * o[3]); }
+                    s += __shfl_xor(s, 16); s += __shfl_xor(s, 32); sacc[ai][m] = s; }
                 asm volatile("" ::: "memory"); }
+        if (fq == 0) {
+#pragma unroll
+            for (int ai = 0; ai < 2; ++ai)
+#pragma unroll
+                for (int m = 0; m < 4; ++m) atomic_addf(ss3 + row0 + ai * 128 + m * 16, sacc[ai][m]); }
     }
 };
 struct EpiUp {
@@ -404,7 +430,7 @@
         for (int rt = 0; rt < RT; ++rt) { acc[rt][0] = (f32x4){0.f, 0.f, 0.f, 0.f}; acc[rt][1] = (f32x4){0.f, 0.f, 0.f, 0.f}; }
         const bf16* ap = A + (size_t)(row0 + fr) * K + w * kw + 8 * fq;
         const bf16* bp = Bt + (size_t)(col0 + fr) * K + w * kw + 8 * fq;
-#pragma unroll 2
+#pragma unroll (RT <= 2 ? 8 : 2)
         for (int k = 0; k < kw; k += 32) {
             const bf16x8 b0 = *(const bf16x8*)(bp + k), b1 = *(const bf16x8*)(bp + (size_t)16 * K + k);
 #pragma unroll
@@ -498,6 +524,50 @@
         const v4u x = *(const v4u*)(zb + (size_t)j * NIN + 8 * c8);
 #pragma unroll
         for (int p = 0; p < 4; ++p) { dst[(8 * c8 + 2 * p) * LDP + j] = (bf16)(x[p] & 0xffffu); dst[(8 * c8 + 2 * p + 1) * LDP + j] = (bf16)(x[p] >> 16); } }
+}
+
+
+struct RopeX { v4u x1[2], x2[2]; };
+struct RopeCS { f32x4 cs[2][4]; };
+struct TileX { v4u x[4]; };
+__device__ __forceinline__ void rope_load(RopeX& r, const bf16* zb, int tid) {
+#pragma unroll
+    for (int it = 0; it < 2; ++it) { const int idx = tid + 512 * it, j = idx >> 3, d8 = idx & 7; r.x1[it] = *(const v4u*)(zb + (size_t)j * NIN + 8 * d8); r.x2[it] = *(const v4u*)(zb + (size_t)j * NIN + 64 + 8 * d8); }
+}
+__device__ __forceinline__ void rope_cs_load(RopeCS& c, const float* rope, int tid) {
+#pragma unroll
+    for (int it = 0; it < 2; ++it) { const int idx = tid + 512 * it, j = idx >> 3, d8 = idx & 7; const f32x4* rp = (const f32x4*)(rope + (size_t)(j * 64 + 8 * d8) * 2);
+#pragma unroll
+        for (int p = 0; p < 4; ++p) c.cs[it][p] = rp[p]; }
+}
+template <bool TRANS, bool DEC>
+__device__ __forceinline__ void rope_commit(LAS bf16* dst, const RopeX& r, const RopeCS& c, float scale, float l2g, int tid) {
+#pragma unroll
+    for (int it = 0; it < 2; ++it) { const int idx = tid + 512 * it, j = idx >> 3, d8 = idx & 7;
+        float sc = scale; if (DEC) sc *= __builtin_amdgcn_exp2f(l2g * (float)(127 - j));
+        float o1[8], o2[8];
+#pragma unroll
+        for (int p = 0; p < 4; ++p) { const f32x4 cs = c.cs[it][p]; const float a0 = lo16(r.x1[it][p]), a1 = hi16(r.x1[it][p]), b0 = lo16(r.x2[it][p]), b1 = hi16(r.x2[it][p]);
+            o1[2 * p] = (a0 * cs[0] - b0 * cs[1]) * sc; o2[2 * p] = (b0 * cs[0] + a0 * cs[1]) * sc;
+            o1[2 * p + 1] = (a1 * cs[2] - b1 * cs[3]) * sc; o2[2 * p + 1] = (b1 * cs[2] + a1 * cs[3]) * sc; }
+        if (!TRANS) { v4u w1, w2;
+#pragma unroll
+            for (int p = 0; p < 4; ++p) { w1[p] = pk2(o1[2 * p], o1[2 * p + 1]); w2[p] = pk2(o2[2 * p], o2[2 * p + 1]); }
+            *(LAS v4u*)(dst + j * LDP + 8 * d8) = w1; *(LAS v4u*)(dst + j * LDP + 64 + 8 * d8) = w2; }
+        else {
+#pragma unroll
+            for (int i = 0; i < 8; ++i) { dst[(8 * d8 + i) * LDP + j] = f2bf(o1[i]); dst[(64 + 8 * d8 + i) * LDP + j] = f2bf(o2[i]); } }
+    }
+}
+__device__ __forceinline__ void tile_load(TileX& t, const bf16* zb, int tid) {
+#pragma unroll
+    for (int it = 0; it < 4; ++it) { const int idx = tid + 512 * it, j = idx >> 4, c8 = idx & 15; t.x[it] = *(const v4u*)(zb + (size_t)j * NIN + 8 * c8); }
+}
+__device__ __forceinline__ void tile_commit_T(LAS bf16* dst, const TileX& t, int tid) {
+#pragma unroll
+    for (int it = 0; it < 4; ++it) { const int idx = tid + 512 * it, j = idx >> 4, c8 = idx & 15;
+#pragma unroll
+        for (int p = 0; p < 4; ++p) { dst[(8 * c8 + 2 * p) * LDP + j] = (bf16)(t.x[it][p] & 0xffffu); dst[(8 * c8 + 2 * p + 1) * LDP + j] = (bf16)(t.x[it][p] >> 16); } }
 }
 
 __global__ void __launch_bounds__(512, 2) mk_fwd(Params a) {
@@ -517,7 +587,7 @@
     float* ROPE = (float*)(ws + WS_ROPE); float* ROPES = (float*)(ws + WS_ROPES);
     bf16* Win_t = (bf16*)(ws + WS_WIN); bf16* Wo_t = (bf16*)(ws + WS_WO); bf16* Wup_t = (bf16*)(ws + WS_WUP); bf16* Wdn_t = (bf16*)(ws + WS_WDN); bf16* Wg_t = (bf16*)(ws + WS_WG); bf16* Wp_t = (bf16*)(ws + WS_WP);
     bf16* AB = (bf16*)(ws + WS_AB); bf16* PB = (bf16*)(ws + WS_PB); bf16* MIX = (bf16*)(ws + WS_MIX); bf16* Z = (bf16*)(ws + WS_Z); bf16* ACT = (bf16*)(ws + WS_ACT);
-    float* KV = (float*)(ws + WS_KV); float* PP = (float*)(ws + WS_PP); float* RAW = (float*)(ws + WS_RAW); float* AS = (float*)(ws + WS_AS);
+    float* KV = (float*)(ws + WS_KV); bf16* PP = (bf16*)(ws + WS_PP); float* RAW = (float*)(ws + WS_RAW); float* AS = (float*)(ws + WS_AS);
 
     volatile LAS unsigned* MISC = (volatile LAS unsigned*)(lds + MISC_OFF);
     if (tid < 64) MISC[tid] = 0u;
@@ -563,33 +633,36 @@
 
     if (IN(2)) {
         { LAS float* qs = (LAS float*)lds; LAS float* ks = qs + 128; LAS float* vs = ks + 128; LAS float* red = vs + 128;
+          const int e4 = tid & 31, dg = tid >> 5;
           for (int u = blk; u < MS * NH; u += G) { const int s = u >> 3, h = u & 7; const bf16* zr = Z + (size_t)(MP + s) * NIN;
+            const float* S0 = state_ret + (size_t)u * 16384 + 4 * e4; float* S1 = out + O_RETS + (size_t)u * 16384 + 4 * e4;
+            f32x4 s0[8];
+#pragma unroll
+            for (int i = 0; i < 8; ++i) s0[i] = __builtin_nontemporal_load((const f32x4*)(S0 + (dg + 16 * i) * 128));
             if (tid < 64) { const float c = ROPES[2 * tid], sn = ROPES[2 * tid + 1];
                 const float q1 = bf2f(zr[128 * h + tid]), q2 = bf2f(zr[128 * h + 64 + tid]), k1 = bf2f(zr[1024 + 128 * h + tid]), k2 = bf2f(zr[1024 + 128 * h + 64 + tid]);
                 qs[tid] = q1 * c - q2 * sn; qs[tid + 64] = q2 * c + q1 * sn; ks[tid] = (k1 * c - k2 * sn) * 0.08838834764831845f; ks[tid + 64] = (k2 * c + k1 * sn) * 0.08838834764831845f; }
             else if (tid < 192) vs[tid - 64] = bf2f(zr[2048 + 128 * h + tid - 64]);
+            unsigned gg = 0u; if (tid < 64) gg = *(const unsigned*)(zr + 3072 + 128 * h + 2 * tid);
             __syncthreads();
-            const int e4 = tid & 31, dg = tid >> 5; const float gamma = 1.0f - __builtin_amdgcn_exp2f((float)(-5 - h));
+            const float gamma = 1.0f - __builtin_amdgcn_exp2f((float)(-5 - h));
             const f32x4 vv = *(const LAS f32x4*)(vs + 4 * e4); f32x4 o = {0.f, 0.f, 0.f, 0.f};
-            const float* S0 = state_ret + (size_t)u * 16384 + 4 * e4; float* S1 = out + O_RETS + (size_t)u * 16384 + 4 * e4;
-            f32x4 s0[8];
-#pragma unroll
-            for (int i = 0; i < 8; ++i) s0[i] = *(const f32x4*)(S0 + (dg + 16 * i) * 128);
-#pragma unroll
-            for (int i = 0; i < 8; ++i) { const int d = dg + 16 * i; const f32x4 sn = s0[i] * gamma + vv * ks[d]; *(f32x4*)(S1 + d * 128) = sn; o += sn * qs[d]; }
+#pragma unroll
+            for (int i = 0; i < 8; ++i) { const int d = dg + 16 * i; const f32x4 sn = s0[i] * gamma + vv * ks[d]; __builtin_nontemporal_store(sn, (f32x4*)(S1 + d * 128)); o += sn * qs[d]; }
             *(LAS f32x4*)(red + dg * 128 + 4 * e4) = o;
             __syncthreads();
             if (tid < 64) { float o0 = 0.f, o1 = 0.f;
 #pragma unroll
                 for (int i = 0; i < 16; ++i) { o0 += red[i * 128 + 2 * tid]; o1 += red[i * 128 + 2 * tid + 1]; }
                 const float r = __builtin_amdgcn_rsqf(wave_sum(o0 * o0 + o1 * o1) * (1.0f / 128.0f) + EPS);
-                const unsigned gg = *(const unsigned*)(zr + 3072 + 128 * h + 2 * tid);
                 *(unsigned*)(MIX + (size_t)(MP + s) * D + 128 * h + 2 * tid) = pk2(o0 * r * lo16(gg), o1 * r * hi16(gg)); }
             __syncthreads(); } }
         { LAS bf16* Kt = (LAS bf16*)lds; LAS bf16* Vt = (LAS bf16*)(lds + TILE_B);
           for (int u = blk; u < 512; u += G) { const int b = u >> 7, h = (u >> 4) & 7, c = u & 15; const size_t R0 = (size_t)b * SEQ + 128 * c;
-            stage_rope<true, true>(Kt, Z + R0 * NIN + 1024 + 128 * h, ROPE + (size_t)(128 * c) * 128, 0.08838834764831845f, a.log2g[h], tid);
-            stage_T(Vt, Z + R0 * NIN + 2048 + 128 * h, tid);
+            RopeX kx; RopeCS cs; TileX vx;
+            rope_load(kx, Z + R0 * NIN + 1024 + 128 * h, tid); rope_cs_load(cs, ROPE + (size_t)(128 * c) * 128, tid); tile_load(vx, Z + R0 * NIN + 2048 + 128 * h, tid);
+            rope_commit<true, true>(Kt, kx, cs, 0.08838834764831845f, a.log2g[h], tid);
+            tile_commit_T(Vt, vx, tid);
             __syncthreads();
             f32x4 acc[8];
 #pragma unroll
@@ -599,7 +672,24 @@
 #pragma unroll
             for (int ct = 0; ct < 8; ++ct) *(f32x4*)(kv + 16 * ct) = acc[ct];
             __syncthreads(); } }
-        for (int row = gw; row < MT; row += NGW) { const bf16* p = Z + (size_t)row * NIN + 5120 + 16 * lane; const v4u x0 = *(const v4u*)p, x1 = *(const v4u*)(p + 8);
+        for (int r0 = gw; r0 < MP; r0 += 2 * NGW) { const int r1 = r0 + NGW;
+            const bf16* p0 = Z + (size_t)r0 * NIN + 5120 + 16 * lane; const bf16* p1 = Z + (size_t)(r1 < MP ? r1 : r0) * NIN + 5120 + 16 * lane;
+            const v4u xa0 = *(const v4u*)p0, xa1 = *(const v4u*)(p0 + 8), xb0 = *(const v4u*)p1, xb1 = *(const v4u*)(p1 + 8);
+            float va[16], vb[16];
+#pragma unroll
+            for (int j = 0; j < 4; ++j) { va[2 * j] = lo16(xa0[j]); va[2 * j + 1] = hi16(xa0[j]); va[8 + 2 * j] = lo16(xa1[j]); va[8 + 2 * j + 1] = hi16(xa1[j]);
+                                          vb[2 * j] = lo16(xb0[j]); vb[2 * j + 1] = hi16(xb0[j]); vb[8 + 2 * j] = lo16(xb1[j]); vb[8 + 2 * j + 1] = hi16(xb1[j]); }
+            float sa = 0.f, sb = 0.f;
+#pragma unroll
+            for (int j = 0; j < 16; ++j) { sa += va[j]; sb += vb[j]; }
+            const float ma = wave_sum(sa) * (1.0f / 1024.0f), mb = wave_sum(sb) * (1.0f / 1024.0f); float qa = 0.f, qb = 0.f;
+#pragma unroll
+            for (int j = 0; j < 16; ++j) { const float da = va[j] - ma, db = vb[j] - mb; qa += da * da; qb += db * db; }
+            const float ra = __builtin_amdgcn_rsqf(wave_sum(qa) * (1.0f / 1024.0f) + EPS), rb = __builtin_amdgcn_rsqf(wave_sum(qb) * (1.0f / 1024.0f) + EPS);
+            if (lane == 0) { STATS[2 * r0] = ma; STATS[2 * r0 + 1] = ra; if (r1 < MP) { STATS[2 * r1] = mb; STATS[2 * r1 + 1] = rb; } } }
+        for (int row = MP + gw; row < MT; row += NGW) { const bf16* p = Z + (size_t)row * NIN + 5120 + 16 * lane; const v4u x0 = *(const v4u*)p, x1 = *(const v4u*)(p + 8);
+            const int s_ = row - MP, c0 = 16 * lane, grp = lane >> 3; const float w00 = gm_ws[grp * 16384], b0 = gm_bs[grp * 128];
+            const bf16* up = Z + (size_t)row * NIN + 4096 + c0; const v4u u0 = *(const v4u*)up, u1 = *(const v4u*)(up + 8);
             float v[16];
 #pragma unroll
             for (int j = 0; j < 4; ++j) { v[2 * j] = lo16(x0[j]); v[2 * j + 1] = hi16(x0[j]); v[8 + 2 * j] = lo16(x1[j]); v[8 + 2 * j + 1] = hi16(x1[j]); }
@@ -610,53 +700,62 @@
 #pragma unroll
             for (int j = 0; j < 16; ++j) { v[j] -= mean; q += v[j] * v[j]; }
             const float rstd = __builtin_amdgcn_rsqf(wave_sum(q) * (1.0f / 1024.0f) + EPS);
-            if (row < MP) { if (lane == 0) { STATS[2 * row] = mean; STATS[2 * row + 1] = rstd; } }
-            else { const int s_ = row - MP, c0 = 16 * lane, grp = lane >> 3; const float w00 = gm_ws[grp * 16384], b0 = gm_bs[grp * 128];
-                const bf16* up = Z + (size_t)row * NIN + 4096 + c0; const v4u u0 = *(const v4u*)up, u1 = *(const v4u*)(up + 8);
-                float uu[16];
-#pragma unroll
-                for (int j = 0; j < 4; ++j) { uu[2 * j] = lo16(u0[j]); uu[2 * j + 1] = hi16(u0[j]); uu[8 + 2 * j] = lo16(u1[j]); uu[8 + 2 * j + 1] = hi16(u1[j]); }
-                float vn[16], mo[16];
-#pragma unroll
-                for (int j = 0; j < 16; ++j) { vn[j] = v[j] * rstd * gm_ln_g[c0 + j] + gm_ln_b[c0 + j]; mo[j] = uu[j] * (w00 * vn[j] + b0); }
-                float* gv = out + O_GMV + (size_t)s_ * 1024 + c0;
-#pragma unroll
-                for (int j = 0; j < 4; ++j) *(f32x4*)(gv + 4 * j) = (f32x4){vn[4 * j], vn[4 * j + 1], vn[4 * j + 2], vn[4 * j + 3]};
-                v4u w0, w1;
-#pragma unroll
-                for (int j = 0; j < 4; ++j) { w0[j] = pk2(mo[2 * j], mo[2 * j + 1]); w1[j] = pk2(mo[8 + 2 * j], mo[8 + 2 * j + 1]); }
-                bf16* mp = MIX + (size_t)row * D + 1024 + c0; *(v4u*)mp = w0; *(v4u*)(mp + 8) = w1; } }
+            float uu[16];
+#pragma unroll
+            for (int j = 0; j < 4; ++j) { uu[2 * j] = lo16(u0[j]); uu[2 * j + 1] = hi16(u0[j]); uu[8 + 2 * j] = lo16(u1[j]); uu[8 + 2 * j + 1] = hi16(u1[j]); }
+            float vn[16], mo[16];
+#pragma unroll
+            for (int j = 0; j < 16; ++j) { vn[j] = v[j] * rstd * gm_ln_g[c0 + j] + gm_ln_b[c0 + j]; mo[j] = uu[j] * (w00 * vn[j] + b0); }
+            float* gv = out + O_GMV + (size_t)s_ * 1024 + c0;
+#pragma unroll
+            for (int j = 0; j < 4; ++j) *(f32x4*)(gv + 4 * j) = (f32x4){vn[4 * j], vn[4 * j + 1], vn[4 * j + 2], vn[4 * j + 3]};
+            v4u w0, w1;
+#pragma unroll
+            for (int j = 0; j < 4; ++j) { w0[j] = pk2(mo[2 * j], mo[2 * j + 1]); w1[j] = pk2(mo[8 + 2 * j], mo[8 + 2 * j + 1]); }
+            bf16* mp = MIX + (size_t)row * D + 1024 + c0; *(v4u*)mp = w0; *(v4u*)(mp + 8) = w1; }
     }
     SEAM(2);
 
     if (IN(3)) {
         LAS bf16* T0 = (LAS bf16*)lds; LAS bf16* T1 = (LAS bf16*)(lds + TILE_B); LAS bf16* T2 = (LAS bf16*)(lds + 2 * TILE_B); LAS bf16* T3 = (LAS bf16*)(lds + 3 * TILE_B);
-        for (int u = blk; u < 512; u += G) { const int b = u >> 7, h = (u >> 4) & 7, c = u & 15; const size_t R0 = (size_t)b * SEQ + 128 * c; const float l2g = a.log2g[h];
-            stage_rope<false, false>(T0, Z + R0 * NIN + 128 * h, ROPE + (size_t)(128 * c) * 128, 1.0f, 0.f, tid);
-            stage_rope<false, false>(T1, Z + R0 * NIN + 1024 + 128 * h, ROPE + (size_t)(128 * c) * 128, 0.08838834764831845f, 0.f, tid);
-            stage_T(T2, Z + R0 * NIN + 2048 + 128 * h, tid);
-            { const float Gc = __builtin_amdgcn_exp2f(l2g * 128.0f); const float* kvb = KV + (size_t)(u - c) * 16384;
+        for (int u = blk; u < 512; u += G) { const int bh = u >> 4, b = bh >> 3, h = bh & 7, c = u < 256 ? (u & 15) : 15 - (u & 15); const size_t R0 = (size_t)b * SEQ + 128 * c; const float l2g = a.log2g[h];
+            const int i_ = 16 * wave + fr;
+            RopeX qx, kx; RopeCS cs; TileX vx; v2u gg[8];
+            const float* kvb = KV + (size_t)bh * 16 * 16384;
+            f32x4 tc[8];
+#pragma unroll
+            for (int i = 0; i < 8; ++i) tc[i] = *(const f32x4*)(kvb + 4 * (tid + 512 * i));
+            rope_load(qx, Z + R0 * NIN + 128 * h, tid); rope_load(kx, Z + R0 * NIN + 1024 + 128 * h, tid); rope_cs_load(cs, ROPE + (size_t)(128 * c) * 128, tid); tile_load(vx, Z + R0 * NIN + 2048 + 128 * h, tid);
+            rope_commit<false, false>(T0, qx, cs, 1.0f, 0.f, tid);
+            rope_commit<false, false>(T1, kx, cs, 0.08838834764831845f, 0.f, tid);
+            asm volatile("" ::: "memory");
+            { const float Gc = __builtin_amdgcn_exp2f(l2g * 128.0f);
               f32x4 sp[8];
 #pragma unroll
               for (int i = 0; i < 8; ++i) sp[i] = (f32x4){0.f, 0.f, 0.f, 0.f};
-              for (int j = 0; j < c; ++j) {
-#pragma unroll
-                  for (int i = 0; i < 8; ++i) sp[i] = sp[i] * Gc + *(const f32x4*)(kvb + (size_t)j * 16384 + 4 * (tid + 512 * i)); }
+              for (int j = 0; j < c; ++j) { f32x4 tn[8];
+#pragma unroll
+                  for (int i = 0; i < 8; ++i) tn[i] = *(const f32x4*)(kvb + (size_t)(j + 1) * 16384 + 4 * (tid + 512 * i));
+#pragma unroll
+                  for (int i = 0; i < 8; ++i) { sp[i] = sp[i] * Gc + tc[i]; tc[i] = tn[i]; } }
               if (c == 15) {
 #pragma unroll
-                  for (int i = 0; i < 8; ++i) *(f32x4*)(out + O_RETP + (size_t)(b * 8 + h) * 16384 + 4 * (tid + 512 * i)) = sp[i] * Gc + *(const f32x4*)(kvb + (size_t)15 * 16384 + 4 * (tid + 512 * i)); }
+                  for (int i = 0; i < 8; ++i) *(f32x4*)(out + O_RETP + (size_t)bh * 16384 + 4 * (tid + 512 * i)) = sp[i] * Gc + tc[i]; }
 #pragma unroll
               for (int i = 0; i < 8; ++i) { const int ch = tid + 512 * i, d = ch >> 5, e4 = ch & 31;
 #pragma unroll
                   for (int t = 0; t < 4; ++t) T3[(4 * e4 + t) * LDP + d] = f2bf(sp[i][t]); } }
+            tile_commit_T(T2, vx, tid);
             __syncthreads();
+            { const bf16* gp = Z + (R0 + i_) * NIN + 3072 + 128 * h + 4 * fq;
+#pragma unroll
+              for (int ct = 0; ct < 8; ++ct) gg[ct] = *(const v2u*)(gp + 16 * ct); }
             f32x4 acc2[8], acc1[8];
 #pragma unroll
             for (int ct = 0; ct < 8; ++ct) { acc2[ct] = (f32x4){0.f, 0.f, 0.f, 0.f}; acc1[ct] = (f32x4){0.f, 0.f, 0.f, 0.f}; }
             mm128(acc2, T0, T3, wave, fr, fq);
             mm128(acc1, T0, T1, wave, fr, fq);
             __syncthreads();
-            const int i_ = 16 * wave + fr;
 #pragma unroll
             for (int ct = 0; ct < 8; ++ct) { float sv[4];
 #pragma unroll
@@ -671,33 +770,42 @@
             for (int ct = 0; ct < 8; ++ct) { acc1[ct] = acc1[ct] + acc2[ct] * qd; ssq += (acc1[ct][0] * acc1[ct][0] + acc1[ct][1] * acc1[ct][1]) + (acc1[ct][2] * acc1[ct][2] + acc1[ct][3] * acc1[ct][3]); }
             ssq += __shfl_xor(ssq, 16); ssq += __shfl_xor(ssq, 32);
             const float rn = __builtin_amdgcn_rsqf(ssq * (1.0f / 128.0f) + EPS);
-            const bf16* gp = Z + (R0 + i_) * NIN + 3072 + 128 * h + 4 * fq; bf16* mp = MIX + (R0 + i_) * D + 128 * h + 4 * fq;
-#pragma unroll
-            for (int ct = 0; ct < 8; ++ct) { const v2u gg = *(const v2u*)(gp + 16 * ct); v2u w;
-                w.x = pk2(acc1[ct][0] * rn * lo16(gg.x), acc1[ct][1] * rn * hi16(gg.x)); w.y = pk2(acc1[ct][2] * rn * lo16(gg.y), acc1[ct][3] * rn * hi16(gg.y)); *(v2u*)(mp + 16 * ct) = w; }
+            bf16* mp = MIX + (R0 + i_) * D + 128 * h + 4 * fq;
+#pragma unroll
+            for (int ct = 0; ct < 8; ++ct) { v2u w;
+                w.x = pk2(acc1[ct][0] * rn * lo16(gg[ct].x), acc1[ct][1] * rn * hi16(gg[ct].x)); w.y = pk2(acc1[ct][2] * rn * lo16(gg[ct].y), acc1[ct][3] * rn * hi16(gg[ct].y)); *(v2u*)(mp + 16 * ct) = w; }
             __syncthreads(); }
         for (int u = blk; u < 512; u += G) { const int b = u >> 7, c = (u >> 3) & 15, grp = u & 7; const size_t R0 = (size_t)b * SEQ + 128 * c;
-#pragma unroll
-            for (int it = 0; it < 4; ++it) { const int idx = tid + 512 * it, t = idx >> 4, s8 = idx & 15; const float* wp = gm_ws + (size_t)grp * 16384 + t * 128 + 8 * s8;
-                const f32x4 w0 = *(const f32x4*)wp, w1 = *(const f32x4*)(wp + 4); float wv[8] = {w0[0], w0[1], w0[2], w0[3], w1[0], w1[1], w1[2], w1[3]};
-#pragma unroll
-                for (int j = 0; j < 8; ++j) if (8 * s8 + j > t) wv[j] = 0.f;
-                v4u w; w.x = pk2(wv[0], wv[1]); w.y = pk2(wv[2], wv[3]); w.z = pk2(wv[4], wv[5]); w.w = pk2(wv[6], wv[7]); *(LAS v4u*)(T0 + t * LDP + 8 * s8) = w; }
-#pragma unroll
-            for (int it = 0; it < 4; ++it) { const int idx = tid + 512 * it, s = idx >> 4, d8 = idx & 15; const v4u x = *(const v4u*)(Z + (R0 + s) * NIN + 5120 + 128 * grp + 8 * d8);
-                const float mean = STATS[2 * (R0 + s)], rstd = STATS[2 * (R0 + s) + 1]; const float* lg = gm_ln_g + 128 * grp + 8 * d8; const float* lb = gm_ln_b + 128 * grp + 8 * d8;
-#pragma unroll
-                for (int p = 0; p < 4; ++p) { T1[(8 * d8 + 2 * p) * LDP + s] = f2bf((lo16(x[p]) - mean) * rstd * lg[2 * p] + lb[2 * p]); T1[(8 * d8 + 2 * p + 1) * LDP + s] = f2bf((hi16(x[p]) - mean) * rstd * lg[2 * p + 1] + lb[2 * p + 1]); } }
+            const int t_ = 16 * wave + fr, d8 = tid & 15;
+            f32x4 wl[4][2]; v4u xv[4]; float st[4][2]; v2u uu[8]; float lg[8], lb[8];
+#pragma unroll
+            for (int it = 0; it < 4; ++it) { const int idx = tid + 512 * it, t = idx >> 4; const float* wp = gm_ws + (size_t)grp * 16384 + t * 128 + 8 * d8;
+                wl[it][0] = *(const f32x4*)wp; wl[it][1] = *(const f32x4*)(wp + 4);
+                xv[it] = *(const v4u*)(Z + (R0 + t) * NIN + 5120 + 128 * grp + 8 * d8); st[it][0] = STATS[2 * (R0 + t)]; st[it][1] = STATS[2 * (R0 + t) + 1]; }
+#pragma unroll
+            for (int j = 0; j < 8; ++j) { lg[j] = gm_ln_g[128 * grp + 8 * d8 + j]; lb[j] = gm_ln_b[128 * grp + 8 * d8 + j]; }
+            const float bsv = gm_bs[grp * 128 + t_];
+#pragma unroll
+            for (int it = 0; it < 4; ++it) { const int idx = tid + 512 * it, t = idx >> 4;
+                float wv[8] = {wl[it][0][0], wl[it][0][1], wl[it][0][2], wl[it][0][3], wl[it][1][0], wl[it][1][1], wl[it][1][2], wl[it][1][3]};
+#pragma unroll
+                for (int j = 0; j < 8; ++j) if (8 * d8 + j > t) wv[j] = 0.f;
+                v4u w; w.x = pk2(wv[0], wv[1]); w.y = pk2(wv[2], wv[3]); w.z = pk2(wv[4], wv[5]); w.w = pk2(wv[6], wv[7]); *(LAS v4u*)(T0 + t * LDP + 8 * d8) = w;
+                const float mean = st[it][0], rstd = st[it][1];
+#pragma unroll
+                for (int p = 0; p < 4; ++p) { T1[(8 * d8 + 2 * p) * LDP + t] = f2bf((lo16(xv[it][p]) - mean) * rstd * lg[2 * p] + lb[2 * p]); T1[(8 * d8 + 2 * p + 1) * LDP + t] = f2bf((hi16(xv[it][p]) - mean) * rstd * lg[2 * p + 1] + lb[2 * p + 1]); } }
             __syncthreads();
+            { const bf16* up = Z + (R0 + t_) * NIN + 4096 + 128 * grp + 4 * fq;
+#pragma unroll
+              for (int ct = 0; ct < 8; ++ct) uu[ct] = *(const v2u*)(up + 16 * ct); }
             f32x4 acc[8];
 #pragma unroll
             for (int ct = 0; ct < 8; ++ct) acc[ct] = (f32x4){0.f, 0.f, 0.f, 0.f};
             mm128(acc, T0, T1, wave, fr, fq);
-            const int t_ = 16 * wave + fr; const float bsv = gm_bs[grp * 128 + t_];
-            const bf16* up = Z + (R0 + t_) * NIN + 4096 + 128 * grp + 4 * fq; bf16* mp = MIX + (R0 + t_) * D + 1024 + 128 * grp + 4 * fq;
-#pragma unroll
-            for (int ct = 0; ct < 8; ++ct) { const v2u uu = *(const v2u*)(up + 16 * ct); v2u w;
-                w.x = pk2((acc[ct][0] + bsv) * lo16(uu.x), (acc[ct][1] + bsv) * hi16(uu.x)); w.y = pk2((acc[ct][2] + bsv) * lo16(uu.y), (acc[ct][3] + bsv) * hi16(uu.y)); *(v2u*)(mp + 16 * ct) = w; }
+            bf16* mp = MIX + (R0 + t_) * D + 1024 + 128 * grp + 4 * fq;
+#pragma unroll
+            for (int ct = 0; ct < 8; ++ct) { v2u w;
+                w.x = pk2((acc[ct][0] + bsv) * lo16(uu[ct].x), (acc[ct][1] + bsv) * hi16(uu[ct].x)); w.y = pk2((acc[ct][2] + bsv) * lo16(uu[ct].y), (acc[ct][3] + bsv) * hi16(uu[ct].y)); *(v2u*)(mp + 16 * ct) = w; }
             __syncthreads(); }
     }
     SEAM(3);
@@ -764,12 +872,12 @@
           pg8::gemm_phase<EpiGate, pg8::StaticOrder, true, true>(lds, g, S, E); }
 #endif
 #ifndef T_C
-        auto f1 = [&](int s, int n, float v) { PP[(size_t)(MP + s) * D + n] = v; };
+        auto f1 = [&](int s, int n, float v) { PP[(size_t)(MP + s) * D + n] = f2bf(v); };
         skinny_gemm<2>(lds, PB + (size_t)MP * PLE, Wp_t, D, PLE, blk, G, f1);
 #endif
 #ifndef T_D
         auto f2 = [&](int s, int n, float v) { const size_t o_ = (size_t)(MP + s) * D + n; const float r2 = __builtin_amdgcn_rsqf(SS2[MP + s] * (1.0f / D) + EPS);
-            const float o = out[o_] + PP[o_] * sigmoid_(r2 * v); out[o_] = o; const float q = half_wave_sum(o * o); if ((lane & 31) == 0) atomic_addf(SS3 + MP + s, q); };
+            const float o = out[o_] + bf2f(PP[o_]) * sigmoid_(r2 * v); out[o_] = o; const float q = half_wave_sum(o * o); if ((lane & 31) == 0) atomic_addf(SS3 + MP + s, q); };
         skinny_gemm<2>(lds, AB + (size_t)MP * D, Wg_t, D, D, blk, G, f2);
 #endif
     }
@@ -806,8 +914,13 @@
     for (int i = 0; i < 64; ++i) p.invf[i] = powf(10000.0f, -(float)i / 64.0f);
     p.use_cg = 0; p.pad = 0;
 #if MK_N_LAUNCHES == 1
+    void* args[] = {&p};
+#ifdef PROBE_K
+    p.ph_lo = 0; p.ph_hi = PROBE_K + 1;
+    (void)hipLaunchCooperativeKernel((const void*)mk_fwd, dim3(grid), dim3(512), args, LDS_BYTES, stream);
+    if (hipMemsetAsync((char*)d_ws + WS_BAR, 0, BAR_BYTES, stream) != hipSuccess) return;
+#endif
     p.ph_lo = 0; p.ph_hi = NPHASE;
-    void* args[] = {&p};
     hipError_t e = hipLaunchCooperativeKernel((const void*)mk_fwd, dim3(grid), dim3(512), args, LDS_BYTES, stream);
     if (e != hipSuccess) fprintf(stderr, "kernel_launch: cooperative launch failed: %s\n", hipGetErrorString(e));
 #else
```

Result: faster. 1.246 ms (-4.2%).
